# Kernel tuning notes

Measured on AMD Instinct MI355X. Metric: run time of the kernel, lower is better.

The kernel has to match this reference:

```python
"""Hybrid streaming encoder trunk: one inference step for two request groups sharing weights.

Layers alternate token mixers (layer i uses mixer i mod 2):
  even layers: differential attention (two softmax maps per head, learned lambda, rotary,
               block-causal chunk mask of CHUNK frames),
  odd layers : stick-breaking attention (sigmoid break probabilities, log-space stick products,
               strictly causal per frame, no positional encoding).
Each layer: x + W_out( silu(gate) * mixer(RMSNorm(x)) ), one combined input projection
[q | k | v | gate] per layer (Mamba-block style widened branch, no separate channel mixer).
Final RMSNorm.

Inputs:
  x_prompt (BATCH, SEQ, D_MODEL)        first SEQ frames of BATCH new streams, positions 0..SEQ-1
  x_sample (DEC_BATCH, DEC_SEQ, D_MODEL) next frames of running streams, positions PAST_LEN..
  cache_k  (DEPTH, DEC_BATCH, PAST_LEN, KV_WIDTH)  per-layer key rows of the past frames
  cache_v  (DEPTH, DEC_BATCH, PAST_LEN, KV_WIDTH)  per-layer value rows
  (even layers: key row = rotated [k1|k2] per head, (DIFF_HEADS, 2, DIFF_DH) flattened;
   value row = (DIFF_HEADS, 2*DIFF_DH) flattened. odd layers: (SB_HEADS, SB_DH) flattened.)
  weights: norm_w (DEPTH, D_MODEL), w_in (DEPTH, D_MODEL, IN_WIDTH), w_out (DEPTH, MIX_WIDTH, D_MODEL),
           diff_lambda (N_DIFF_LAYERS, 4, DIFF_DH) [lambda_q1, lambda_k1, lambda_q2, lambda_k2],
           diff_subln_w (N_DIFF_LAYERS, 2*DIFF_DH), final_norm_w (D_MODEL,)
Returns the tuple:
  (y_prompt     (BATCH, SEQ, D_MODEL),
   y_sample     (DEC_BATCH, DEC_SEQ, D_MODEL),
   new_k_prompt (DEPTH, BATCH, SEQ, KV_WIDTH),
   new_v_prompt (DEPTH, BATCH, SEQ, KV_WIDTH),
   new_k_sample (DEPTH, DEC_BATCH, DEC_SEQ, KV_WIDTH),
   new_v_sample (DEPTH, DEC_BATCH, DEC_SEQ, KV_WIDTH))
"""
import math, functools
import jax, jax.numpy as jnp
from jax import lax

D_MODEL = 1024
BATCH = 2
SEQ = 16384
DEPTH = 4
DEC_BATCH = 16
DEC_SEQ = 64
PAST_LEN = 2048

CHUNK = 64
QBLOCK = 128
KBLOCK = 128
MIX_WIDTH = D_MODEL
IN_WIDTH = 4 * MIX_WIDTH
DIFF_HEADS = 4
DIFF_DH = 128
SB_HEADS = 4
SB_DH = 256
KV_WIDTH = MIX_WIDTH
ROPE_THETA = 10000.0
EPS = 1e-6
NEG_INF = -1e30
N_DIFF_LAYERS = (DEPTH + 1) // 2


def _rmsnorm(x, g):
    xf = x.astype(jnp.float32)
    y = xf * lax.rsqrt(jnp.mean(xf * xf, axis=-1, keepdims=True) + EPS) * g.astype(jnp.float32)
    return y.astype(x.dtype)


def _rope(x, pos):
    half = x.shape[-1] // 2
    inv = ROPE_THETA ** (-jnp.arange(half, dtype=jnp.float32) / half)
    ang = pos.astype(jnp.float32)[:, None] * inv[None, :]
    cos = jnp.cos(ang)[None, :, None, :]
    sin = jnp.sin(ang)[None, :, None, :]
    xf = x.astype(jnp.float32)
    x1, x2 = xf[..., :half], xf[..., half:]
    return jnp.concatenate([x1 * cos - x2 * sin, x2 * cos + x1 * sin], axis=-1).astype(x.dtype)


def _rev_cumsum(x):
    S = x.shape[-1]
    nkb = -(-S // KBLOCK)
    pad = nkb * KBLOCK - S
    xp = jnp.pad(x, [(0, 0)] * (x.ndim - 1) + [(0, pad)])
    xb = xp.reshape(*x.shape[:-1], nkb, KBLOCK)
    ar = jnp.arange(KBLOCK)
    tri = (ar[:, None] >= ar[None, :]).astype(x.dtype)
    within = jnp.einsum('...nj,js->...ns', xb, tri, precision=lax.Precision.HIGHEST)
    tot = jnp.sum(xb, axis=-1)
    an = jnp.arange(nkb)
    btri = (an[:, None] > an[None, :]).astype(x.dtype)
    after = jnp.einsum('...m,mn->...n', tot, btri, precision=lax.Precision.HIGHEST)
    out = (within + after[..., None]).reshape(*x.shape[:-1], nkb * KBLOCK)
    return out[..., :S]


def _attend(block_fn, q, k_all, v_all, P):
    B, T = q.shape[0], q.shape[1]
    nb = T // QBLOCK if (T % QBLOCK == 0 and T > QBLOCK) else 1
    blk = T // nb
    outs = []
    for b in range(nb):
        end = P + (b + 1) * blk
        q_pos = P + b * blk + jnp.arange(blk, dtype=jnp.int32)
        k_pos = jnp.arange(end, dtype=jnp.int32)
        outs.append(block_fn(q[:, b * blk:(b + 1) * blk], q_pos,
                             k_all[:, :end], v_all[:, :end], k_pos))
    return outs[0] if nb == 1 else jnp.concatenate(outs, axis=1)


def _diff_block(q_blk, qpos_blk, k_all, v_all, kpos, lam):
    s = jnp.einsum('bqhmd,bkhmd->bhmqk', q_blk, k_all,
                   preferred_element_type=jnp.float32) * (DIFF_DH ** -0.5)
    visible = (kpos // CHUNK)[None, :] <= (qpos_blk // CHUNK)[:, None]
    s = jnp.where(visible, s, NEG_INF)
    p = jax.nn.softmax(s, axis=-1)
    w = p[:, :, 0] - lam * p[:, :, 1]
    return jnp.einsum('bhqk,bkhe->bqhe', w.astype(v_all.dtype), v_all)


def _sb_block(q_blk, qpos_blk, k_all, v_all, kpos):
    z = jnp.einsum('bqhd,bkhd->bhqk', q_blk, k_all,
                   preferred_element_type=jnp.float32) * (SB_DH ** -0.5)
    earlier = kpos[None, :] < qpos_blk[:, None]
    log_keep = jnp.where(earlier, jax.nn.log_sigmoid(-z), 0.0)
    a = jnp.where(earlier, jnp.exp(z + _rev_cumsum(log_keep)), 0.0)
    return jnp.einsum('bhqk,bkhd->bqhd', a.astype(v_all.dtype), v_all)


def _diff_mixer(h, past_k, past_v, w_in_l, w_out_l, lam_vecs, subln_w, lam_init):
    B, T, _ = h.shape
    P = 0 if past_k is None else past_k.shape[1]
    q_pos = P + jnp.arange(T, dtype=jnp.int32)
    q, k, v, g = jnp.split(h @ w_in_l, 4, axis=-1)
    q = _rope(q.reshape(B, T, 2 * DIFF_HEADS, DIFF_DH), q_pos).reshape(B, T, DIFF_HEADS, 2, DIFF_DH)
    k_rows = _rope(k.reshape(B, T, 2 * DIFF_HEADS, DIFF_DH), q_pos).reshape(B, T, KV_WIDTH)
    v_rows = v
    if past_k is None:
        k_all, v_all = k_rows, v_rows
    else:
        k_all = jnp.concatenate([past_k, k_rows], axis=1)
        v_all = jnp.concatenate([past_v, v_rows], axis=1)
    lf = lam_vecs.astype(jnp.float32)
    lam = jnp.exp(jnp.sum(lf[0] * lf[1])) - jnp.exp(jnp.sum(lf[2] * lf[3])) + lam_init
    block = functools.partial(_diff_block, lam=lam)
    o = _attend(block, q,
                k_all.reshape(B, P + T, DIFF_HEADS, 2, DIFF_DH),
                v_all.reshape(B, P + T, DIFF_HEADS, 2 * DIFF_DH), P)
    o = _rmsnorm(o, subln_w) * (1.0 - lam_init)
    o = o.reshape(B, T, MIX_WIDTH) * jax.nn.silu(g)
    return o @ w_out_l, k_rows, v_rows


def _sb_mixer(h, past_k, past_v, w_in_l, w_out_l):
    B, T, _ = h.shape
    P = 0 if past_k is None else past_k.shape[1]
    q, k_rows, v_rows, g = jnp.split(h @ w_in_l, 4, axis=-1)
    if past_k is None:
        k_all, v_all = k_rows, v_rows
    else:
        k_all = jnp.concatenate([past_k, k_rows], axis=1)
        v_all = jnp.concatenate([past_v, v_rows], axis=1)
    o = _attend(_sb_block, q.reshape(B, T, SB_HEADS, SB_DH),
                k_all.reshape(B, P + T, SB_HEADS, SB_DH),
                v_all.reshape(B, P + T, SB_HEADS, SB_DH), P)
    o = o.reshape(B, T, MIX_WIDTH) * jax.nn.silu(g)
    return o @ w_out_l, k_rows, v_rows


def setup_inputs(seed: int = 0) -> dict:
    key = jax.random.key(seed)
    ks = jax.random.split(key, 10)
    f32 = jnp.float32
    x_prompt = jax.random.normal(ks[0], (BATCH, SEQ, D_MODEL), f32)
    x_sample = jax.random.normal(ks[1], (DEC_BATCH, DEC_SEQ, D_MODEL), f32)
    cache_k = jax.random.normal(ks[2], (DEPTH, DEC_BATCH, PAST_LEN, KV_WIDTH), f32)
    cache_v = jax.random.normal(ks[3], (DEPTH, DEC_BATCH, PAST_LEN, KV_WIDTH), f32)
    norm_w = 1.0 + 0.01 * jax.random.normal(ks[4], (DEPTH, D_MODEL), f32)
    w_in = jax.random.normal(ks[5], (DEPTH, D_MODEL, IN_WIDTH), f32) * (D_MODEL ** -0.5)
    w_out = jax.random.normal(ks[6], (DEPTH, MIX_WIDTH, D_MODEL), f32) * (MIX_WIDTH ** -0.5)
    diff_lambda = 0.1 * jax.random.normal(ks[7], (N_DIFF_LAYERS, 4, DIFF_DH), f32)
    diff_subln_w = 1.0 + 0.01 * jax.random.normal(ks[8], (N_DIFF_LAYERS, 2 * DIFF_DH), f32)
    final_norm_w = 1.0 + 0.01 * jax.random.normal(ks[9], (D_MODEL,), f32)
    return {"x_prompt": x_prompt, "x_sample": x_sample, "cache_k": cache_k, "cache_v": cache_v,
            "norm_w": norm_w, "w_in": w_in, "w_out": w_out, "diff_lambda": diff_lambda,
            "diff_subln_w": diff_subln_w, "final_norm_w": final_norm_w}


def reference(x_prompt, x_sample, cache_k, cache_v, norm_w, w_in, w_out, diff_lambda,
              diff_subln_w, final_norm_w):
    yp, ys = x_prompt, x_sample
    kp_list, vp_list, ks_list, vs_list = [], [], [], []
    for i in range(DEPTH):
        hp = _rmsnorm(yp, norm_w[i])
        hs = _rmsnorm(ys, norm_w[i])
        if i % 2 == 0:
            j = i // 2
            lam_init = 0.8 - 0.6 * math.exp(-0.3 * i)
            mix = functools.partial(_diff_mixer, w_in_l=w_in[i], w_out_l=w_out[i],
                                    lam_vecs=diff_lambda[j], subln_w=diff_subln_w[j],
                                    lam_init=lam_init)
        else:
            mix = functools.partial(_sb_mixer, w_in_l=w_in[i], w_out_l=w_out[i])
        op, kp, vp = mix(hp, None, None)
        os_, ks_, vs_ = mix(hs, cache_k[i], cache_v[i])
        yp = yp + op
        ys = ys + os_
        kp_list.append(kp)
        vp_list.append(vp)
        ks_list.append(ks_)
        vs_list.append(vs_)
    y_prompt = _rmsnorm(yp, final_norm_w)
    y_sample = _rmsnorm(ys, final_norm_w)
    new_k_prompt = jnp.stack(kp_list, axis=0)
    new_v_prompt = jnp.stack(vp_list, axis=0)
    new_k_sample = jnp.stack(ks_list, axis=0)
    new_v_sample = jnp.stack(vs_list, axis=0)
    return (y_prompt, y_sample, new_k_prompt, new_v_prompt, new_k_sample, new_v_sample)
```

## Files before the change

kernel.hip:

```cpp
#include <hip/hip_runtime.h>
#include <cstdio>
#include <cstdint>

#ifndef MK_PER_PHASE
#define MK_PER_PHASE 0
#endif

constexpr int D = 1024, NBATCH = 2, SEQ = 16384, DEPTH = 4, DBATCH = 16, DSEQ = 64, PAST = 2048;
constexpr int MP = NBATCH * SEQ, MS = DBATCH * DSEQ, MTOT = MP + MS;
constexpr int NIN = 4 * D;
constexpr float EPS = 1e-6f;
constexpr size_t OY_P = 0, OY_S = OY_P + (size_t)MP * D, OK_P = OY_S + (size_t)MS * D, OV_P = OK_P + (size_t)DEPTH * MP * D,
                 OK_S = OV_P + (size_t)DEPTH * MP * D, OV_S = OK_S + (size_t)DEPTH * MS * D, O_END = OV_S + (size_t)DEPTH * MS * D;
constexpr size_t WS_CTL = 0, CTL_BYTES = 65536;
constexpr size_t WS_WIN = WS_CTL + CTL_BYTES;
constexpr size_t WS_WOUT = WS_WIN + (size_t)DEPTH * NIN * D * 2;
constexpr size_t WS_COS = WS_WOUT + (size_t)DEPTH * D * D * 2;
constexpr size_t WS_SIN = WS_COS + (size_t)SEQ * 64 * 4;
constexpr size_t WS_H = WS_SIN + (size_t)SEQ * 64 * 4;
constexpr size_t WS_QKVG = WS_H + (size_t)MTOT * D * 2;
constexpr size_t WS_Y = WS_QKVG + (size_t)MTOT * NIN * 2;
constexpr size_t WS_CK = WS_Y + (size_t)MTOT * D * 4;
constexpr size_t WS_CV = WS_CK + (size_t)DEPTH * DBATCH * PAST * D * 2;
constexpr size_t WS_END = WS_CV + (size_t)DEPTH * DBATCH * PAST * D * 2;
constexpr int CW_BAR = 0;
constexpr int CW_KM = 4096;
constexpr int CW_TMO = 4096 + 256;

typedef unsigned short bf16_t;
typedef short bf16x8 __attribute__((ext_vector_type(8)));
typedef short s16x4 __attribute__((ext_vector_type(4)));
typedef float f32x16 __attribute__((ext_vector_type(16)));
typedef float f32x4 __attribute__((ext_vector_type(4)));
typedef float f32x2 __attribute__((ext_vector_type(2)));
typedef unsigned u32x4 __attribute__((ext_vector_type(4)));
typedef unsigned u32x2 __attribute__((ext_vector_type(2)));
#define LAS __attribute__((address_space(3)))
#define GAS __attribute__((address_space(1)))
template <class T> __device__ __forceinline__ T* as_global(T* p) { return (T*)(GAS T*)p; }

__device__ __forceinline__ unsigned cvtpk(float lo, float hi) { unsigned r; asm volatile("v_cvt_pk_bf16_f32 %0, %1, %2" : "=v"(r) : "v"(lo), "v"(hi)); return r; }
__device__ __forceinline__ float bf_lo(unsigned w) { return __uint_as_float(w << 16); }
__device__ __forceinline__ float bf_hi(unsigned w) { return __uint_as_float(w & 0xffff0000u); }
__device__ __forceinline__ float bf2f(bf16_t b) { return __uint_as_float(((unsigned)b) << 16); }
__device__ __forceinline__ float wave_sum(float v) { for (int o = 32; o >= 1; o >>= 1) v += __shfl_xor(v, o); return v; }
__device__ __forceinline__ float wave_max(float v) { for (int o = 32; o >= 1; o >>= 1) v = fmaxf(v, __shfl_xor(v, o)); return v; }

#define XB_TMO      128
#define XB_XCNT(j)  (256  + 64 * (j))
#define XB_XSUB(j)  (1280 + 64 * (j))
#define XB_XGEN(j)  (2304 + 64 * (j))
#define XB_TOP      3328
#define XB_TOPGEN   3392
#define XCD_BAR_WORDS 3456
#define XB_SPIN_CAP (1u << 22)
__device__ __forceinline__ unsigned xb_ld(unsigned* p)              { return __hip_atomic_load(p, __ATOMIC_RELAXED, __HIP_MEMORY_SCOPE_AGENT); }
__device__ __forceinline__ unsigned xb_add(unsigned* p, unsigned v) { return __hip_atomic_fetch_add(p, v, __ATOMIC_RELAXED, __HIP_MEMORY_SCOPE_AGENT); }
__device__ __forceinline__ unsigned xb_xcc_id() { return (unsigned)__builtin_amdgcn_s_getreg((3 << 11) | 20) & 0xFu; }
#define XB_SPIN(cond, bar) do { unsigned _sp = 0; while (cond) { __builtin_amdgcn_s_sleep(1); \
    if ((++_sp & 255u) == 0u) { if (xb_ld(&(bar)[XB_TMO])) break; if (_sp > XB_SPIN_CAP) { atomicAdd(&(bar)[XB_TMO], 1u); break; } } } } while (0)
struct XcdBarrier { unsigned* bar; unsigned x; volatile LAS unsigned* st; };
__device__ __forceinline__ XcdBarrier xcd_barrier_post(unsigned* bar, volatile LAS unsigned* st) {
    XcdBarrier b; b.bar = bar; b.x = xb_xcc_id(); b.st = st;
    if (threadIdx.x == 0) (void)xb_add(&bar[XB_XCNT(b.x)], 1u);
    return b;
}
__device__ __forceinline__ void xcd_barrier_complete(unsigned* bar, unsigned x, unsigned& nloc, unsigned& nx) {
    const unsigned G = gridDim.x * gridDim.y * gridDim.z;
    unsigned sum, cnt, mine, sp = 0u;
    for (;;) {
        sum = 0u; cnt = 0u; mine = 0u;
#pragma unroll
        for (unsigned j = 0; j < 16; ++j) { const unsigned c = xb_ld(&bar[XB_XCNT(j)]); sum += c; cnt += (c > 0u) ? 1u : 0u; mine = (j == x) ? c : mine; }
        if (sum == G) break;
        __builtin_amdgcn_s_sleep(1);
        if ((++sp & 255u) == 0u) { if (xb_ld(&bar[XB_TMO])) break; if (sp > XB_SPIN_CAP) { atomicAdd(&bar[XB_TMO], 1u); break; } }
    }
    nloc = mine > 0u ? mine : 1u; nx = cnt > 0u ? cnt : 1u;
}
__device__ __forceinline__ void xcd_barrier(const XcdBarrier& b) {
    asm volatile("s_waitcnt vmcnt(0)" ::: "memory");
    __syncthreads();
    if (threadIdx.x == 0) {
        unsigned* bar = b.bar;
        __builtin_amdgcn_s_waitcnt(0);
        unsigned nloc = b.st[0], nx = b.st[1];
        if (nloc == 0u) { xcd_barrier_complete(bar, b.x, nloc, nx); b.st[0] = nloc; b.st[1] = nx; }
        const unsigned old = xb_add(&bar[XB_XSUB(b.x)], 1u);
        const unsigned gen = old / nloc;
        if (old + 1u == (gen + 1u) * nloc) {
            __builtin_amdgcn_fence(__ATOMIC_RELEASE, "agent");
            asm volatile("s_waitcnt vmcnt(0)" ::: "memory");
            const unsigned og = xb_add(&bar[XB_TOP], 1u);
            const unsigned tg = og / nx;
            if (og + 1u == (tg + 1u) * nx) xb_add(&bar[XB_TOPGEN], 1u);
            else XB_SPIN(xb_ld(&bar[XB_TOPGEN]) == tg, bar);
            __builtin_amdgcn_fence(__ATOMIC_ACQUIRE, "agent");
            xb_add(&bar[XB_XGEN(b.x)], 1u);
            asm volatile("s_waitcnt vmcnt(0)" ::: "memory");
        } else {
            XB_SPIN(xb_ld(&bar[XB_XGEN(b.x)]) == gen, bar);
            __builtin_amdgcn_fence(__ATOMIC_ACQUIRE, "agent");
            asm volatile("s_waitcnt vmcnt(0)" ::: "memory");
        }
    }
    __syncthreads();
}

namespace pg8 {
constexpr int BM = 256, BK = 64, HALF = 128, HTB = HALF * BK * 2, STAGE_BYTES = 8 * HTB, NXCD = 8, WGM = 8;
__host__ __device__ __forceinline__ int lds_byte(int r, int c) { const int st = (r >> 4) * 2 + (c >> 5), rr = r & 15, cc = c & 31, ob = rr * 64 + cc * 2; return st * 1024 + (ob ^ (((ob >> 9) & 1) << 5)); }
__host__ __device__ __forceinline__ void stage_rc(int b, int& R, int& C) { const int st = b / 1024, sb = b % 1024, swz = sb ^ (((sb >> 9) & 1) << 5); R = (st >> 1) * 16 + swz / 64; C = (st & 1) * 32 + (swz % 64) / 2; }
__host__ __device__ __forceinline__ int perm32(int rho) { const int n = rho >> 4, i = rho & 15; return 8 * (i >> 2) + 4 * n + (i & 3); }
struct Unit { int pm, pn; };
struct Gemm { const bf16_t* A; const bf16_t* Bt; int M, N, K; };
struct StaticOrder {
    int nM, nN, nwg, G, c;
    __host__ __device__ void init(int M, int N, int G_, int c_) { nM = M / BM; nN = N / BM; nwg = nM * nN; G = G_; c = c_; }
    __host__ __device__ bool next(int i, Unit& u) const {
        const long L = (long)i * G + c; if (L >= nwg) return false;
        int wgid = (int)L; { const int q = nwg / NXCD, r = nwg % NXCD, xcd = wgid % NXCD, off = wgid / NXCD; wgid = (xcd < r ? xcd * (q + 1) : r * (q + 1) + (xcd - r) * q) + off; }
        const int nig = WGM * nN, gid = wgid / nig, fm = gid * WGM, gsz = (nM - fm) < WGM ? (nM - fm) : WGM;
        u.pm = fm + ((wgid % nig) % gsz); u.pn = (wgid % nig) / gsz; return true;
    }
};

template <class Epi>
__device__ __forceinline__ void gemm_phase(LAS unsigned char* lds, const Gemm g, const StaticOrder& S, const Epi& E) {
    int tid = threadIdx.x; asm volatile("" : "+v"(tid));
    const int wid = __builtin_amdgcn_readfirstlane(tid >> 6), lane = tid & 63, wr = wid >> 2, wc = wid & 3, fr = lane & 15, fq = lane >> 4;
    const int K = g.K, nt = K / BK;
    unsigned voffA[2], voffB[2];
#pragma unroll
    for (int i = 0; i < 2; ++i) { int R, C; stage_rc(tid * 16 + i * 8192, R, C); const int Rb = Epi::brow(R);
        voffA[i] = (unsigned)(R * K + C) * 2u; voffB[i] = (unsigned)(Rb * K + C) * 2u; }
    const size_t kstep = (size_t)(BK * 2);
    const size_t hstep = (size_t)HALF * K * 2;
    const size_t hstepB = (size_t)Epi::BHROWS * K * 2;
    const size_t tstep = 2 * hstep;
    const unsigned ldsw = (unsigned)wid * 1024u;
    const int aoff = lds_byte(wr * 64 + fr, fq * 8), boff = lds_byte(wc * 32 + fr, fq * 8);
#define PG8_SA(b, h) (((b) * 2 + (h)) * HTB)
#define PG8_SB(b, h) ((4 + (b) * 2 + (h)) * HTB)
#define PG8_STAGE(bufoff, gbase, voff) do { _Pragma("unroll") for (int _i = 0; _i < 2; ++_i) \
        __builtin_amdgcn_global_load_lds((const unsigned*)((const char*)(gbase) + (voff)[_i]), (LAS unsigned*)(lds + (bufoff) + ldsw + _i * 8192), 16, 0, 0); } while (0)
#define PG8_LDA(dst, b, h) do { _Pragma("unroll") for (int m = 0; m < 4; ++m) _Pragma("unroll") for (int k = 0; k < 2; ++k) dst[m][k] = *(const LAS bf16x8*)(lds + PG8_SA(b, h) + aoff + m * 2048 + k * 1024); } while (0)
#define PG8_LDB(dst, b, h) do { _Pragma("unroll") for (int n = 0; n < 2; ++n) _Pragma("unroll") for (int k = 0; k < 2; ++k) dst[n][k] = *(const LAS bf16x8*)(lds + PG8_SB(b, h) + boff + n * 2048 + k * 1024); } while (0)
#define PG8_MMA(ai, bj, At, Bt) do { __builtin_amdgcn_s_setprio(1); _Pragma("unroll") for (int m = 0; m < 4; ++m) _Pragma("unroll") for (int n = 0; n < 2; ++n) _Pragma("unroll") for (int k = 0; k < 2; ++k) \
        acc[ai][bj][m][n] = __builtin_amdgcn_mfma_f32_16x16x32_bf16(Bt[n][k], At[m][k], acc[ai][bj][m][n], 0, 0, 0); __builtin_amdgcn_s_setprio(0); } while (0)
#define PG8_WAIT_V(n) asm volatile("s_waitcnt vmcnt(" #n ")" ::: "memory")
#define PG8_WAIT_L(n) asm volatile("s_waitcnt lgkmcnt(" #n ")" ::: "memory")
#define PG8_BAR __builtin_amdgcn_s_barrier()
#define PG8_SCHED __builtin_amdgcn_sched_barrier(0)
    Unit cur, nxt; int ui = 0;
    if (!S.next(0, cur)) return;
    f32x4 acc[2][2][4][2];
#pragma unroll
    for (int a = 0; a < 2; ++a)
#pragma unroll
        for (int b = 0; b < 2; ++b)
#pragma unroll
            for (int m = 0; m < 4; ++m)
#pragma unroll
                for (int n = 0; n < 2; ++n) acc[a][b][m][n] = (f32x4){0.f, 0.f, 0.f, 0.f};
    bf16x8 At[4][2], B0[2][2], B1[2][2];
    const char* cA = (const char*)g.A + (size_t)cur.pm * tstep; const char* cB = (const char*)g.Bt + (size_t)cur.pn * tstep;
    PG8_STAGE(PG8_SB(0, 0), cB, voffB); PG8_STAGE(PG8_SA(0, 0), cA, voffA); PG8_STAGE(PG8_SB(0, 1), cB + hstepB, voffB); PG8_STAGE(PG8_SA(0, 1), cA + hstep, voffA);
    if (wr == 1) PG8_BAR;
    PG8_WAIT_V(4); PG8_BAR;
    PG8_STAGE(PG8_SB(1, 0), cB + kstep, voffB); PG8_STAGE(PG8_SA(1, 0), cA + kstep, voffA); PG8_STAGE(PG8_SB(1, 1), cB + hstepB + kstep, voffB);
    PG8_WAIT_V(6); PG8_BAR;
    for (;;) {
        const bool has_next = S.next(ui + 1, nxt);
        const char* nA = has_next ? (const char*)g.A + (size_t)nxt.pm * tstep : cA; const char* nB = has_next ? (const char*)g.Bt + (size_t)nxt.pn * tstep : cB;
        for (int t = 0; t < nt; t += 2) {
            const bool last = (t == nt - 2);
            const char* a1 = cA + (size_t)(t + 1) * kstep;
            const char* a2 = last ? nA : cA + (size_t)(t + 2) * kstep; const char* b2 = last ? nB : cB + (size_t)(t + 2) * kstep;
            const char* a3 = a2 + kstep; const char* b3 = b2 + kstep;
            PG8_LDB(B0, 0, 0); PG8_SCHED; PG8_LDA(At, 0, 0); PG8_STAGE(PG8_SA(1, 1), a1 + hstep, voffA);
            PG8_WAIT_L(8); PG8_BAR; PG8_WAIT_L(0); PG8_MMA(0, 0, At, B0); PG8_BAR; PG8_SCHED;
            PG8_LDB(B1, 0, 1); PG8_STAGE(PG8_SB(0, 0), b2, voffB);
            PG8_BAR; PG8_WAIT_L(0); PG8_MMA(0, 1, At, B1); PG8_BAR;
            PG8_LDA(At, 0, 1); PG8_STAGE(PG8_SA(0, 0), a2, voffA);
            PG8_BAR; PG8_WAIT_L(0); PG8_MMA(1, 0, At, B0); PG8_BAR; PG8_SCHED;
            PG8_STAGE(PG8_SB(0, 1), b2 + hstepB, voffB);
            PG8_WAIT_V(6); PG8_BAR; PG8_MMA(1, 1, At, B1); PG8_BAR;
            PG8_LDB(B0, 1, 0); PG8_SCHED; PG8_LDA(At, 1, 0); PG8_STAGE(PG8_SA(0, 1), a2 + hstep, voffA);
            PG8_WAIT_L(8); PG8_BAR; PG8_WAIT_L(0); PG8_MMA(0, 0, At, B0); PG8_BAR; PG8_SCHED;
            PG8_LDB(B1, 1, 1); PG8_STAGE(PG8_SB(1, 0), b3, voffB);
            PG8_BAR; PG8_WAIT_L(0); PG8_MMA(0, 1, At, B1); PG8_BAR;
            PG8_LDA(At, 1, 1); PG8_STAGE(PG8_SA(1, 0), a3, voffA);
            PG8_BAR; PG8_WAIT_L(0); PG8_MMA(1, 0, At, B0); PG8_BAR; PG8_SCHED;
            PG8_STAGE(PG8_SB(1, 1), b3 + hstepB, voffB);
            PG8_WAIT_V(6); PG8_BAR; PG8_MMA(1, 1, At, B1); PG8_BAR;
        }
        E(acc, cur, wr, wc, fr, fq);
        if (!has_next) break;
#pragma unroll
        for (int a = 0; a < 2; ++a)
#pragma unroll
            for (int b = 0; b < 2; ++b)
#pragma unroll
                for (int m = 0; m < 4; ++m)
#pragma unroll
                    for (int n = 0; n < 2; ++n) acc[a][b][m][n] = (f32x4){0.f, 0.f, 0.f, 0.f};
        cur = nxt; cA = nA; cB = nB; ++ui;
    }
    PG8_WAIT_V(0);
    if (wr == 0) PG8_BAR;
    PG8_BAR;
#undef PG8_SA
#undef PG8_SB
#undef PG8_STAGE
#undef PG8_LDA
#undef PG8_LDB
#undef PG8_MMA
#undef PG8_WAIT_V
#undef PG8_WAIT_L
#undef PG8_BAR
#undef PG8_SCHED
}
}

struct EpiIn {
    static constexpr int BHROWS = 64;
    __host__ __device__ static __forceinline__ int brow(int R) { const int wc = R >> 5; return 128 * (wc >> 1) + 32 * (wc & 1) + pg8::perm32(R & 31); }
    bf16_t* qkvg; float* out; const float* cosT; int l;
    __device__ __forceinline__ void operator()(const f32x4 (&acc)[2][2][4][2], const pg8::Unit& u, int wr, int wc, int fr, int fq) const {
        float* ob = out; asm volatile("" : "+s"(ob)); ob = as_global(ob);
        const int rope = (l & 1) ^ 1;
        float* outk_p = ob + OK_P + (size_t)l * MP * D; float* outv_p = ob + OV_P + (size_t)l * MP * D;
        float* outk_s = ob + OK_S + (size_t)l * MS * D; float* outv_s = ob + OV_S + (size_t)l * MS * D;
        const float* sinT = cosT + (size_t)SEQ * 64;
        const int sec = u.pn >> 2, ct = (u.pn & 3) * 256 + 128 * (wc >> 1) + 32 * (wc & 1) + 8 * fq;
        const int row0 = u.pm * 256 + wr * 64 + fr;
        const bool prompt = u.pm < (MP / 256);
        const bool dof = (sec == 1) || (sec == 2);
        float* fo = (sec == 1) ? (prompt ? outk_p : outk_s - (size_t)MP * D) : (prompt ? outv_p : outv_s - (size_t)MP * D);
        const bool dorope = rope && sec < 2;
        const float qs = (!rope && sec == 0) ? 0.0625f : 1.0f;
        const int dcol = 32 * (wc & 1) + 8 * fq;
#pragma unroll
        for (int ai = 0; ai < 2; ++ai)
#pragma unroll
            for (int m = 0; m < 4; ++m) {
                const int row = row0 + ai * 128 + m * 16;
                f32x4 v[2][2];
#pragma unroll
                for (int bj = 0; bj < 2; ++bj)
#pragma unroll
                    for (int n = 0; n < 2; ++n) v[bj][n] = acc[ai][bj][m][n] * qs;
                if (dorope) {
                    const int pos = prompt ? (row & (SEQ - 1)) : PAST + ((row - MP) & (DSEQ - 1));
#pragma unroll
                    for (int n = 0; n < 2; ++n) {
                        const f32x4 c = *(const f32x4*)(cosT + (size_t)pos * 64 + dcol + 4 * n), s = *(const f32x4*)(sinT + (size_t)pos * 64 + dcol + 4 * n);
                        const f32x4 x1 = v[0][n], x2 = v[1][n];
                        v[0][n] = x1 * c - x2 * s; v[1][n] = x2 * c + x1 * s;
                    }
                }
                bf16_t* qp = qkvg + (size_t)row * NIN + sec * 1024 + ct;
#pragma unroll
                for (int bj = 0; bj < 2; ++bj) {
                    u32x4 w; w.x = cvtpk(v[bj][0][0], v[bj][0][1]); w.y = cvtpk(v[bj][0][2], v[bj][0][3]); w.z = cvtpk(v[bj][1][0], v[bj][1][1]); w.w = cvtpk(v[bj][1][2], v[bj][1][3]);
                    *(u32x4*)(qp + bj * 64) = w;
                }
                if (dof) {
                    GAS float* fp = (GAS float*)(fo + (size_t)row * D + ct);
#pragma unroll
                    for (int bj = 0; bj < 2; ++bj) { *(GAS f32x4*)(fp + bj * 64) = v[bj][0]; *(GAS f32x4*)(fp + bj * 64 + 4) = v[bj][1]; }
                }
            }
    }
};
struct EpiOut {
    static constexpr int BHROWS = 128;
    __host__ __device__ static __forceinline__ int brow(int R) { return R; }
    const float* yin_p; const float* yin_s; float* yout;
    __device__ __forceinline__ void operator()(const f32x4 (&acc)[2][2][4][2], const pg8::Unit& u, int wr, int wc, int fr, int fq) const {
        const int row0 = u.pm * 256 + wr * 64 + fr, col0 = u.pn * 256 + wc * 32 + 4 * fq;
        const float* yi = (u.pm < (MP / 256)) ? yin_p : yin_s;
#pragma unroll
        for (int ai = 0; ai < 2; ++ai)
#pragma unroll
            for (int m = 0; m < 4; ++m) { const size_t ro = (size_t)(row0 + ai * 128 + m * 16) * D + col0;
#pragma unroll
                for (int bj = 0; bj < 2; ++bj)
#pragma unroll
                    for (int n = 0; n < 2; ++n) *(f32x4*)(yout + ro + bj * 128 + n * 16) = *(const f32x4*)(yi + ro + bj * 128 + n * 16) + acc[ai][bj][m][n]; }
    }
};

constexpr int NW = 8, NTHR = 512;
constexpr int LDS_MAIN = 131072, LDS_SCR = LDS_MAIN, LDS_SCR_BYTES = 8 * 512, LDS_MISC = LDS_SCR + LDS_SCR_BYTES, LDS_BYTES = LDS_MISC + 256;

__device__ __forceinline__ int ltid() { int t = threadIdx.x; asm volatile("" : "+v"(t)); return t; }
__device__ __forceinline__ void norm_phase(const float* xp, const float* xs  , const float* g, bf16_t* hb, float* op, float* os  , int mode) {
    const int tid = ltid(), lane = tid & 63, wid = tid >> 6;
    f32x4 gw[4];
#pragma unroll
    for (int i = 0; i < 2; ++i) { gw[2 * i] = *(const f32x4*)(g + i * 512 + lane * 8); gw[2 * i + 1] = *(const f32x4*)(g + i * 512 + lane * 8 + 4); }
    for (int row = blockIdx.x * NW + wid; row < MTOT; row += gridDim.x * NW) {
        const float* x = (row < MP ? xp : xs) + (size_t)row * D;
        f32x4 v[4];
#pragma unroll
        for (int i = 0; i < 2; ++i) { v[2 * i] = *(const f32x4*)(x + i * 512 + lane * 8); v[2 * i + 1] = *(const f32x4*)(x + i * 512 + lane * 8 + 4); }
        float s = 0.f;
#pragma unroll
        for (int i = 0; i < 4; ++i) s += v[i][0] * v[i][0] + v[i][1] * v[i][1] + v[i][2] * v[i][2] + v[i][3] * v[i][3];
        s = wave_sum(s);
        const float r = 1.0f / sqrtf(s * (1.0f / D) + EPS);
#pragma unroll
        for (int i = 0; i < 4; ++i) v[i] = v[i] * r * gw[i];
        if (mode == 0) {
#pragma unroll
            for (int i = 0; i < 2; ++i) { u32x4 w; w.x = cvtpk(v[2 * i][0], v[2 * i][1]); w.y = cvtpk(v[2 * i][2], v[2 * i][3]); w.z = cvtpk(v[2 * i + 1][0], v[2 * i + 1][1]); w.w = cvtpk(v[2 * i + 1][2], v[2 * i + 1][3]);
                *(u32x4*)(hb + (size_t)row * D + i * 512 + lane * 8) = w; }
        } else {
            float* o = (row < MP ? op : os) + (size_t)row * D;
#pragma unroll
            for (int i = 0; i < 2; ++i) { *(f32x4*)(o + i * 512 + lane * 8) = v[2 * i]; *(f32x4*)(o + i * 512 + lane * 8 + 4) = v[2 * i + 1]; }
        }
    }
}
__device__ __forceinline__ void transpose_weights(const float* W, bf16_t* Wt, int N, int nmat, LAS float* sm) {
    const int tid = ltid();
    const int tilesN = N / 64, tilesK = D / 128, per = tilesN * tilesK, total = per * nmat;
    for (int t = blockIdx.x; t < total; t += gridDim.x) {
        const int mat = t / per, tt = t % per, tk = tt / tilesN, tn = tt % tilesN;
        const float* src = W + (size_t)mat * D * N + (size_t)(tk * 128) * N + tn * 64;
        __syncthreads();
#pragma unroll
        for (int p = 0; p < 4; ++p) { const int r = p * 32 + (tid >> 4), c = (tid & 15) * 4; *(LAS f32x4*)(sm + r * 68 + c) = *(const f32x4*)(src + (size_t)r * N + c); }
        __syncthreads();
        const int n = tid & 63, kc = tid >> 6;
        unsigned w[8];
#pragma unroll
        for (int i = 0; i < 8; ++i) w[i] = cvtpk(sm[(kc * 16 + 2 * i) * 68 + n], sm[(kc * 16 + 2 * i + 1) * 68 + n]);
        bf16_t* dst = Wt + (size_t)mat * N * D + (size_t)(tn * 64 + n) * D + tk * 128 + kc * 16;
        *(u32x4*)dst = (u32x4){w[0], w[1], w[2], w[3]}; *(u32x4*)(dst + 8) = (u32x4){w[4], w[5], w[6], w[7]};
    }
    __syncthreads();
}
__device__ __forceinline__ void convert_bf16(const float* src, bf16_t* dst, size_t n) {
    const size_t stride = (size_t)gridDim.x * NTHR * 8;
    const int tid = ltid();
    for (size_t i = ((size_t)blockIdx.x * NTHR + tid) * 8; i < n; i += stride) {
        const f32x4 a = __builtin_nontemporal_load((const f32x4*)(src + i)), b = __builtin_nontemporal_load((const f32x4*)(src + i + 4));
        u32x4 w; w.x = cvtpk(a[0], a[1]); w.y = cvtpk(a[2], a[3]); w.z = cvtpk(b[0], b[1]); w.w = cvtpk(b[2], b[3]);
        *(u32x4*)(dst + i) = w;
    }
}
__device__ __forceinline__ void rope_table(float* cosT, float* sinT) {
    const int tid = ltid();
    for (int i = blockIdx.x * NTHR + tid; i < SEQ * 64; i += gridDim.x * NTHR) {
        const int pos = i >> 6, d = i & 63;
        const float inv = (float)pow(10000.0, -(double)d / 64.0);
        const float ang = (float)pos * inv;
        cosT[i] = (float)cos((double)ang); sinT[i] = (float)sin((double)ang);
    }
}


namespace att {
constexpr int KBUF = 32768, VBUF = 32768, LV0 = 65536;
__device__ __forceinline__ int swap23(int k) { return (k & ~0xC) | ((k & 4) << 1) | ((k & 8) >> 1); }
__device__ __forceinline__ int v_rd_base(int lane) { return ((lane & 3) << 3) | (((lane >> 2) & 3) << 6) | (((lane >> 4) & 1) << 5) | (((lane >> 5) & 1) << 8); }
constexpr int v_rd_off(int d0, int ks, int half) { return d0 * 512 + ks * 8192 + half * 4096; }
__device__ __forceinline__ int crow(int r, int hi) { return (r & 3) + 8 * (r >> 2) + 4 * hi; }
#define SBAR() __builtin_amdgcn_sched_barrier(0)
#define WGBAR() do { asm volatile("" ::: "memory"); __builtin_amdgcn_s_barrier(); asm volatile("" ::: "memory"); } while (0)
#define GLDS(gp, lp) __builtin_amdgcn_global_load_lds((const unsigned*)(gp), (LAS unsigned*)(lp), 16, 0, 0)
#define PK4(P, B_, OUT) do { unsigned a0 = cvtpk(P[B_+0], P[B_+1]), a1 = cvtpk(P[B_+2], P[B_+3]);                          \
        unsigned b0 = cvtpk(P[B_+4], P[B_+5]), b1 = cvtpk(P[B_+6], P[B_+7]);                                             \
        auto r0 = __builtin_amdgcn_permlane32_swap(a0, b0, false, false); auto r1 = __builtin_amdgcn_permlane32_swap(a1, b1, false, false); \
        u32x4 w = {r0[0], r1[0], r0[1], r1[1]}; OUT = *reinterpret_cast<bf16x8*>(&w); } while (0)
#define TRRD(dst, addr, off) asm volatile("ds_read_b64_tr_b16 %0, %1 offset:%2" : "=&v"(dst) : "v"(addr), "i"(off) : "memory")
#define PV_D0(o_, vb, d0) do { s16x4 l0, l1, l2, l3, h0, h1, h2, h3; constexpr int b_ = v_rd_off(d0, 0, 0);   \
        TRRD(l0, vb, b_); TRRD(h0, vb, b_ + 4096); TRRD(l1, vb, b_ + 8192); TRRD(h1, vb, b_ + 12288); TRRD(l2, vb, b_ + 16384); TRRD(h2, vb, b_ + 20480); TRRD(l3, vb, b_ + 24576); TRRD(h3, vb, b_ + 28672); \
        asm volatile("s_waitcnt lgkmcnt(0)" ::: "memory"); SBAR();             \
        o_ = __builtin_amdgcn_mfma_f32_32x32x16_bf16(pa0, (bf16x8){l0[0], l0[1], l0[2], l0[3], h0[0], h0[1], h0[2], h0[3]}, o_, 0, 0, 0);   \
        o_ = __builtin_amdgcn_mfma_f32_32x32x16_bf16(pa1, (bf16x8){l1[0], l1[1], l1[2], l1[3], h1[0], h1[1], h1[2], h1[3]}, o_, 0, 0, 0);   \
        o_ = __builtin_amdgcn_mfma_f32_32x32x16_bf16(pa2, (bf16x8){l2[0], l2[1], l2[2], l2[3], h2[0], h2[1], h2[2], h2[3]}, o_, 0, 0, 0);   \
        o_ = __builtin_amdgcn_mfma_f32_32x32x16_bf16(pa3, (bf16x8){l3[0], l3[1], l3[2], l3[3], h3[0], h3[1], h3[2], h3[3]}, o_, 0, 0, 0); } while (0)

struct KVSrc { const char* k0; const char* k1; unsigned vd0, vd1; int stride0, stride1, nsplit; };
__device__ __forceinline__ void kv_tile(const KVSrc& s, int j, const char*& kt, const char*& vt, int& strideB) {
    const bool first = j < s.nsplit;
    strideB = first ? s.stride0 : s.stride1;
    const size_t off = (size_t)(first ? j : j - s.nsplit) * 64 * strideB;
    kt = (first ? s.k0 : s.k1) + off; vt = kt + (first ? s.vd0 : s.vd1);
}
__device__ __forceinline__ void issue_V(LAS unsigned char* lds, int buf, const char* vt, int strideB, int wid, int lane) {
    const int kV = swap23(8 * wid + ((lane & 31) >> 2));
    const char* src = vt + (size_t)kV * strideB + (lane >> 5) * 64 + (lane & 3) * 16;
    LAS unsigned char* dst = lds + LV0 + buf * VBUF + wid * 4096;
#pragma unroll
    for (int jj = 0; jj < 4; ++jj) GLDS(src + jj * 128, dst + jj * 1024);
}

struct DItem { const bf16_t* q; KVSrc kv; int nt_lo, nt_hi; bf16_t* o; };
__device__ __forceinline__ void issue_K2(LAS unsigned char* lds, int buf, const char* kt, int strideB, int wid, int lane) {
    const int map = wid >> 2, jrow = wid & 3, rowL = 4 * jrow + (lane >> 4);
    const char* src = kt + (size_t)rowL * strideB + map * 256 + (((lane & 15) ^ rowL) << 4);
    LAS unsigned char* dst = lds + buf * KBUF + map * 16384 + jrow * 1024;
#pragma unroll
    for (int jj = 0; jj < 4; ++jj) GLDS(src + (size_t)jj * 16 * strideB, dst + jj * 4096);
}
constexpr float DSCALE = 0.08838834764831845f, DC2 = 1.4426950408889634f * DSCALE, DTHR = 6.f;

__device__ __forceinline__ void diff_item(const DItem& it, LAS unsigned char* lds, float lam, float post, const float* subw) {
    int tid = threadIdx.x; asm volatile("" : "+v"(tid));
    const int wid = __builtin_amdgcn_readfirstlane(tid >> 6), lane = tid & 63, r32 = lane & 31, hi = lane >> 5;
    const int grp = wid >> 2, wq = wid & 3;
    const int ntw = (wq < 2) ? it.nt_lo : it.nt_hi, NT = it.nt_lo > it.nt_hi ? it.nt_lo : it.nt_hi;
    LAS float* ws = (LAS float*)(lds + LDS_SCR) + wid * 64; LAS float* li_l = ws; LAS float* al_l = ws + 32;
    bf16x8 qr[8];
    if (ntw > 0) { const bf16_t* qp = it.q + (size_t)(wq * 32 + r32) * NIN + grp * 128 + hi * 8;
#pragma unroll
        for (int d0 = 0; d0 < 8; ++d0) qr[d0] = *(const bf16x8*)(qp + d0 * 16); }
    else {
#pragma unroll
        for (int d0 = 0; d0 < 8; ++d0) qr[d0] = (bf16x8){0, 0, 0, 0, 0, 0, 0, 0}; }
    f32x16 o[8];
#pragma unroll
    for (int d0 = 0; d0 < 8; ++d0) o[d0] = f32x16{};
    float m_reg = -1e30f, l_reg = 0.f;
    bf16x8 pa0 = {}, pa1 = {}, pa2 = {}, pa3 = {};
    const int xh = (r32 >> 1) & 7;
    LAS unsigned char* krd = lds + grp * 16384 + r32 * 256 + ((hi ^ (r32 & 1)) << 4);
    const int vb0 = (int)(uintptr_t)(lds + LV0) + v_rd_base(lane);
    const char* kt; const char* vt; int sB;
#define ISSUE_K(t_) do { kv_tile(it.kv, (t_), kt, vt, sB); issue_K2(lds, (t_) & 1, kt, sB, wid, lane); } while (0)
#define ISSUE_V(t_) do { kv_tile(it.kv, (t_), kt, vt, sB); issue_V(lds, (t_) & 1, vt, sB, wid, lane); } while (0)
#define WAIT_BAR(issued) do { if (issued) asm volatile("s_waitcnt vmcnt(4)" ::: "memory"); else asm volatile("s_waitcnt vmcnt(0)" ::: "memory"); WGBAR(); } while (0)
    ISSUE_K(0); ISSUE_V(0);
    asm volatile("s_waitcnt vmcnt(0)" ::: "memory"); WGBAR();
    if (grp == 1) { const bool is = 1 < NT; if (is) ISSUE_K(1); WAIT_BAR(is); }
    for (int t = 0; t < NT; ++t) {
        const bool isx = t + 1 < NT;
        if (isx) { if (grp == 0) ISSUE_K(t + 1); else ISSUE_V(t + 1); }
        if (t < ntw) {
            f32x16 p0 = f32x16{}, p1 = f32x16{};
            LAS unsigned char* kb = krd + (t & 1) * KBUF;
#pragma unroll
            for (int d0 = 0; d0 < 8; ++d0) { LAS unsigned char* a = kb + ((d0 ^ xh) << 5);
                const bf16x8 b0 = *(const LAS bf16x8*)a, b1 = *(const LAS bf16x8*)(a + 8192);
                p0 = __builtin_amdgcn_mfma_f32_32x32x16_bf16(b0, qr[d0], p0, 0, 0, 0);
                p1 = __builtin_amdgcn_mfma_f32_32x32x16_bf16(b1, qr[d0], p1, 0, 0, 0); }
            float pmax = p0[0];
#pragma unroll
            for (int r = 1; r < 16; ++r) pmax = fmaxf(pmax, p0[r]);
#pragma unroll
            for (int r = 0; r < 16; ++r) pmax = fmaxf(pmax, p1[r]);
            { auto rr = __builtin_amdgcn_permlane32_swap(__float_as_uint(pmax), __float_as_uint(pmax), false, false);
              pmax = fmaxf(__uint_as_float(rr[0]), __uint_as_float(rr[1])); }
            float mn, alpha;
            if (__builtin_expect(__all((pmax - m_reg) * DSCALE <= DTHR), 1)) { mn = m_reg; alpha = 1.f; }
            else { mn = fmaxf(m_reg, pmax); alpha = __builtin_amdgcn_exp2f((m_reg - mn) * DC2); m_reg = mn; }
            const float mnL = -mn * DC2;
            float ps = 0.f;
#pragma unroll
            for (int r = 0; r < 16; ++r) { p0[r] = __builtin_amdgcn_exp2f(fmaf(p0[r], DC2, mnL)); ps += p0[r]; }
#pragma unroll
            for (int r = 0; r < 16; ++r) { p1[r] = __builtin_amdgcn_exp2f(fmaf(p1[r], DC2, mnL)); ps += p1[r]; }
            { auto rr = __builtin_amdgcn_permlane32_swap(__float_as_uint(ps), __float_as_uint(ps), false, false);
              ps = __uint_as_float(rr[0]) + __uint_as_float(rr[1]); }
            l_reg = l_reg * alpha + ps;
            PK4(p0, 0, pa0); PK4(p0, 8, pa1); PK4(p1, 0, pa2); PK4(p1, 8, pa3);
            if (__any(alpha < 1.f)) {
                if (hi == 0) al_l[r32] = alpha;
                asm volatile("s_waitcnt lgkmcnt(0)" ::: "memory");
#pragma unroll
                for (int r = 0; r < 16; ++r) { const float a = al_l[crow(r, hi)];
#pragma unroll
                    for (int d0 = 0; d0 < 8; ++d0) o[d0][r] *= a; }
            }
        }
        WAIT_BAR(isx);
        const bool isy = (grp == 0) ? (t + 1 < NT) : (t + 2 < NT);
        if (isy) { if (grp == 0) ISSUE_V(t + 1); else ISSUE_K(t + 2); }
        if (t < ntw) {
            const int vb = vb0 + (t & 1) * VBUF;
            PV_D0(o[0], vb, 0); PV_D0(o[1], vb, 1); PV_D0(o[2], vb, 2); PV_D0(o[3], vb, 3);
            PV_D0(o[4], vb, 4); PV_D0(o[5], vb, 5); PV_D0(o[6], vb, 6); PV_D0(o[7], vb, 7);
        }
        WAIT_BAR(isy);
    }
    if (grp == 0) WGBAR();
#undef ISSUE_K
#undef ISSUE_V
    const bool active = ntw > 0;
    if (active) {
        if (hi == 0) li_l[r32] = (grp == 0 ? 1.f : -lam) / l_reg;
        asm volatile("s_waitcnt lgkmcnt(0)" ::: "memory");
#pragma unroll
        for (int r = 0; r < 16; ++r) { const float a = li_l[crow(r, hi)];
#pragma unroll
            for (int d0 = 0; d0 < 8; ++d0) o[d0][r] *= a; }
        if (grp == 1) {
#pragma unroll
            for (int r = 0; r < 16; ++r) { LAS float* xp = (LAS float*)(lds + (wq * 32 + crow(r, hi)) * 1024) + r32;
#pragma unroll
                for (int d0 = 0; d0 < 8; ++d0) xp[d0 * 32] = o[d0][r]; }
        }
    }
    asm volatile("s_waitcnt lgkmcnt(0)" ::: "memory"); WGBAR();
    if (active && grp == 0) {
        float sw[8];
#pragma unroll
        for (int d0 = 0; d0 < 8; ++d0) sw[d0] = subw[d0 * 32 + r32] * post;
#pragma unroll
        for (int r = 0; r < 16; ++r) {
            const int row = wq * 32 + crow(r, hi);
            LAS float* xp = (LAS float*)(lds + row * 1024) + r32;
            float ssq = 0.f;
#pragma unroll
            for (int d0 = 0; d0 < 8; ++d0) { o[d0][r] += xp[d0 * 32]; ssq += o[d0][r] * o[d0][r]; }
#pragma unroll
            for (int sh = 1; sh < 32; sh <<= 1) ssq += __shfl_xor(ssq, sh);
            const float rs = 1.0f / sqrtf(ssq * (1.0f / 256.0f) + EPS);
            const bf16_t* gp = it.q + 3072 + (size_t)row * NIN + r32;
            bf16_t* op = it.o + (size_t)row * D + r32;
#pragma unroll
            for (int d0 = 0; d0 < 8; ++d0) {
                const float gv = bf2f(gp[d0 * 32]);
                const float val = o[d0][r] * rs * sw[d0] * gv / (1.0f + __expf(-gv));
                const float vn = __shfl_xor(val, 1);
                if ((r32 & 1) == 0) *(unsigned*)(op + d0 * 32) = cvtpk(val, vn);
            }
        }
    }
    asm volatile("s_waitcnt vmcnt(0) lgkmcnt(0)" ::: "memory"); WGBAR();
}

struct SItem { const bf16_t* q; KVSrc kv; int P0, nrows, jstart; bf16_t* o; };
__device__ __forceinline__ void issue_K1(LAS unsigned char* lds, int buf, const char* kt, int strideB, int wid, int lane) {
    const int rowL = 2 * wid + (lane >> 5);
    const char* src = kt + (size_t)rowL * strideB + (((lane & 31) ^ rowL) << 4);
    LAS unsigned char* dst = lds + buf * KBUF + wid * 1024;
#pragma unroll
    for (int jj = 0; jj < 4; ++jj) GLDS(src + (size_t)jj * 16 * strideB, dst + jj * 8192);
}
constexpr float LOG2E = 1.4426950408889634f, LN2 = 0.6931471805599453f;

#define SB_HALF(HALF_, PA, PB) do {                                                                                                                   \
        f32x16 z = f32x16{};                                                                                                                        \
        _Pragma("unroll") for (int d0 = 0; d0 < 16; ++d0) { const bf16x8 kf = *(const LAS bf16x8*)(kb + ((d0 ^ xh) << 5) + (HALF_) * 16384);         \
            z = __builtin_amdgcn_mfma_f32_32x32x16_bf16(kf, qr[d0], z, 0, 0, 0); }                                                                  \
        float L[16];                                                                                                                                \
        _Pragma("unroll") for (int r = 0; r < 16; ++r) { const float t_ = __builtin_amdgcn_exp2f(-fabsf(z[r]) * LOG2E);                               \
            L[r] = -(fmaxf(z[r], 0.f) + LN2 * __builtin_amdgcn_logf(1.0f + t_));                                                                    \
            if (diag && (32 * (HALF_) + crow(r, hi)) >= lim) L[r] = 0.f; }                                                                           \
        float Te[4], To[4];                                                                                                                         \
        _Pragma("unroll") for (int i = 0; i < 4; ++i) { L[4 * i + 2] += L[4 * i + 3]; L[4 * i + 1] += L[4 * i + 2]; L[4 * i] += L[4 * i + 1];       \
            auto rr = __builtin_amdgcn_permlane32_swap(__float_as_uint(L[4 * i]), __float_as_uint(L[4 * i]), false, false);                          \
            Te[i] = __uint_as_float(rr[0]); To[i] = __uint_as_float(rr[1]); }                                                                        \
        float run = C;                                                                                                                              \
        _Pragma("unroll") for (int i = 3; i >= 0; --i) { const float eo = run; run += To[i]; const float ee = run; run += Te[i];                    \
            const float off = hi ? eo : ee;                                                                                                         \
            _Pragma("unroll") for (int e = 0; e < 4; ++e) { const int r = 4 * i + e;                                                                  \
                float a = __builtin_amdgcn_exp2f((z[r] + L[r] + off) * LOG2E);                                                                      \
                if (diag && (32 * (HALF_) + crow(r, hi)) >= lim) a = 0.f;                                                                            \
                z[r] = a; } }                                                                                                                       \
        C = run;                                                                                                                                    \
        PK4(z, 0, PA); PK4(z, 8, PB);                                                                                                               \
    } while (0)

__device__ __forceinline__ void sb_item(const SItem& it, LAS unsigned char* lds) {
    int tid = threadIdx.x; asm volatile("" : "+v"(tid));
    const int wid = __builtin_amdgcn_readfirstlane(tid >> 6), lane = tid & 63, r32 = lane & 31, hi = lane >> 5;
    const int dh = wid >> 2, wq = wid & 3;
    const bool active = wq * 32 < it.nrows;
    volatile LAS unsigned* flags = (volatile LAS unsigned*)(lds + LDS_MISC + 64);
    bf16x8 qr[16];
    if (active) { const bf16_t* qp = it.q + (size_t)(wq * 32 + r32) * NIN + hi * 8;
#pragma unroll
        for (int d0 = 0; d0 < 16; ++d0) qr[d0] = *(const bf16x8*)(qp + d0 * 16); }
    else {
#pragma unroll
        for (int d0 = 0; d0 < 16; ++d0) qr[d0] = (bf16x8){0, 0, 0, 0, 0, 0, 0, 0}; }
    f32x16 o[4];
#pragma unroll
    for (int dd = 0; dd < 4; ++dd) o[dd] = f32x16{};
    float C = 0.f;
    const int P0w = it.P0 + 32 * wq, jw = P0w >> 6, lim = (P0w & 63) + r32;
    const int xh = (r32 >> 1) & 7;
    LAS unsigned char* krd = lds + r32 * 512 + ((hi ^ (r32 & 1)) << 4);
    const int vb0 = (int)(uintptr_t)(lds + LV0) + v_rd_base(lane) + dh * 4 * 512;
    const char* kt; const char* vt; int sB;
    bool done = !active;
    kv_tile(it.kv, it.jstart, kt, vt, sB); issue_K1(lds, 0, kt, sB, wid, lane); issue_V(lds, 0, vt, sB, wid, lane);
    asm volatile("s_waitcnt vmcnt(0)" ::: "memory"); WGBAR();
    for (int itn = 0;; ++itn) {
        const int j = it.jstart - itn, b = itn & 1;
        if (j > 0) { kv_tile(it.kv, j - 1, kt, vt, sB); issue_K1(lds, b ^ 1, kt, sB, wid, lane); issue_V(lds, b ^ 1, vt, sB, wid, lane); }
        if (!done && j <= jw) {
            const bool diag = (j == jw);
            LAS unsigned char* kb = krd + b * KBUF;
            bf16x8 pa0, pa1, pa2, pa3;
            SB_HALF(1, pa2, pa3);
            SB_HALF(0, pa0, pa1);
            const int vb = vb0 + b * VBUF;
            PV_D0(o[0], vb, 0); PV_D0(o[1], vb, 1); PV_D0(o[2], vb, 2); PV_D0(o[3], vb, 3);
            if (__all(C <= -104.f)) done = true;
        }
        if (lane == 0) flags[b * 8 + wid] = done ? 1u : 0u;
        asm volatile("s_waitcnt vmcnt(0) lgkmcnt(0)" ::: "memory"); WGBAR();
        if (j == 0) break;
        const unsigned f = (lane < 8) ? flags[b * 8 + lane] : 1u;
        if (!__any(f == 0u)) break;
    }
    asm volatile("s_waitcnt vmcnt(0) lgkmcnt(0)" ::: "memory"); WGBAR();
    if (active) {
#pragma unroll
        for (int r = 0; r < 16; ++r) {
            const int row = wq * 32 + crow(r, hi);
            const bf16_t* gp = it.q + 3072 + (size_t)row * NIN + dh * 128 + r32;
            bf16_t* op = it.o + (size_t)row * D + dh * 128 + r32;
#pragma unroll
            for (int dd = 0; dd < 4; ++dd) {
                const float gv = bf2f(gp[dd * 32]);
                const float val = o[dd][r] * gv / (1.0f + __expf(-gv));
                const float vn = __shfl_xor(val, 1);
                if ((r32 & 1) == 0) *(unsigned*)(op + dd * 32) = cvtpk(val, vn);
            }
        }
    }
}
}

#define CAS __attribute__((address_space(4)))
#define KARGS() const CAS unsigned char* kp_ = (const CAS unsigned char*)__builtin_amdgcn_kernarg_segment_ptr(); asm volatile("" : "+s"(kp_))
#define KIN(i) as_global(*(const float* const CAS*)(kp_ + 8 * (i)))
#define KOUT() as_global(*(float* const CAS*)(kp_ + 80))
#define KWS() as_global(*(unsigned char* const CAS*)(kp_ + 88))
__global__ void __launch_bounds__(NTHR, 2) fwd(const float* in0, const float* in1, const float* in2, const float* in3, const float* in4, const float* in5, const float* in6,
                                               const float* in7, const float* in8, const float* in9, float* out_, unsigned char* ws_, int ph_lo, int ph_hi) {
    extern __shared__ __attribute__((aligned(16))) unsigned char lds_raw[];
    LAS unsigned char* lds = (LAS unsigned char*)lds_raw;
    const int G = gridDim.x, bx = blockIdx.x;
    volatile LAS unsigned* misc = (volatile LAS unsigned*)(lds + LDS_MISC);
    if (threadIdx.x < 64) misc[threadIdx.x] = 0u;
    __syncthreads();
    XcdBarrier bar; bar.x = 0; bar.st = misc;
    { KARGS(); bar.bar = (unsigned*)(KWS() + WS_CTL) + CW_BAR; }
    if (!MK_PER_PHASE) bar = xcd_barrier_post(bar.bar, misc);
#define GRID_BAR() do { if (!MK_PER_PHASE) xcd_barrier(bar); } while (0)
    int lo, hi_; { KARGS(); lo = *(const int CAS*)(kp_ + 96); hi_ = *(const int CAS*)(kp_ + 100); }
#define IN(k) (lo <= (k) && (k) < hi_)
#define PHASE_PTRS() \
    KARGS(); unsigned char* ws = KWS(); \
    unsigned* ctl = (unsigned*)(ws + WS_CTL); (void)ctl; \
    bf16_t* H = (bf16_t*)(ws + WS_H); bf16_t* QKVG = (bf16_t*)(ws + WS_QKVG); float* Y = (float*)(ws + WS_Y); (void)H; (void)QKVG; (void)Y; \
    float* out = KOUT(); (void)out;
    if (IN(0)) {
        PHASE_PTRS();
        transpose_weights(KIN(5), (bf16_t*)(ws + WS_WIN), NIN, DEPTH, (LAS float*)lds);
        transpose_weights(KIN(6), (bf16_t*)(ws + WS_WOUT), D, DEPTH, (LAS float*)lds);
        rope_table((float*)(ws + WS_COS), (float*)(ws + WS_SIN));
        convert_bf16(KIN(2), (bf16_t*)(ws + WS_CK), (size_t)DEPTH * DBATCH * PAST * D);
        convert_bf16(KIN(3), (bf16_t*)(ws + WS_CV), (size_t)DEPTH * DBATCH * PAST * D);
        norm_phase(KIN(0), KIN(1) - (size_t)MP * D, KIN(4), H, nullptr, nullptr, 0);
        GRID_BAR();
    }
    for (int l = 0; l < DEPTH; ++l) {
        const int pb = 1 + 4 * l;
        const bool even = (l & 1) == 0;
        if (IN(pb)) {
            PHASE_PTRS();
            bf16_t* WIN = (bf16_t*)(ws + WS_WIN); float* COS = (float*)(ws + WS_COS);
            pg8::Gemm g{H, WIN + (size_t)l * NIN * D, MTOT, NIN, D}; pg8::StaticOrder S; S.init(MTOT, NIN, G, bx);
            EpiIn E{QKVG, out, COS, l};
#ifndef NO_GIN
            pg8::gemm_phase<EpiIn>(lds, g, S, E);
#endif
            GRID_BAR();
        }
        if (IN(pb + 1)) {
            PHASE_PTRS();
            bf16_t* CK = (bf16_t*)(ws + WS_CK);
            if (even) {
                const int lane = ltid() & 63;
                const float* lf = KIN(7) + (size_t)(l >> 1) * 4 * 128;
                const float s1 = wave_sum(lf[lane] * lf[128 + lane] + lf[64 + lane] * lf[192 + lane]);
                const float s2 = wave_sum(lf[256 + lane] * lf[384 + lane] + lf[320 + lane] * lf[448 + lane]);
                const float lam_init = (l == 0) ? 0.2f : 0.47071301834358406f;
                const float lam = __expf(s1) - __expf(s2) + lam_init;
                const float* subw = KIN(8) + (size_t)(l >> 1) * 256;
                for (int id = bx; id < 576; id += G) {
                    if (id < 512) {
                        const int bh = id & 7, pi = id >> 3, b = bh >> 2, h = bh & 3;
                        for (int pass = 0; pass < 2; ++pass) {
                            const int x = pass == 0 ? 127 - pi : pi;
                            const size_t row0 = (size_t)b * SEQ + (size_t)x * 128;
                            att::DItem it;
                            it.q = QKVG + row0 * NIN + h * 256;
                            it.kv.k0 = (const char*)(QKVG + (size_t)b * SEQ * NIN + 1024 + h * 256); it.kv.k1 = it.kv.k0; it.kv.vd0 = 2048u; it.kv.vd1 = 2048u;
                            it.kv.stride0 = NIN * 2; it.kv.stride1 = NIN * 2; it.kv.nsplit = 1 << 30;
                            it.nt_lo = 2 * x + 1; it.nt_hi = 2 * x + 2;
                            it.o = H + row0 * D + h * 256;
#ifndef NO_DIFF
                            att::diff_item(it, lds, lam, 1.0f - lam_init, subw);
#endif
                        }
                    } else {
                        const int s = id - 512, sb = s >> 2, h = s & 3;
                        const size_t row0 = (size_t)MP + (size_t)sb * DSEQ;
                        att::DItem it;
                        it.q = QKVG + row0 * NIN + h * 256;
                        it.kv.k0 = (const char*)(CK + ((size_t)(l * DBATCH + sb) * PAST) * D + h * 256); it.kv.vd0 = (unsigned)(WS_CV - WS_CK);
                        it.kv.stride0 = D * 2; it.kv.nsplit = PAST / 64;
                        it.kv.k1 = (const char*)(QKVG + row0 * NIN + 1024 + h * 256); it.kv.vd1 = 2048u; it.kv.stride1 = NIN * 2;
                        it.nt_lo = PAST / 64 + 1; it.nt_hi = 0;
                        it.o = H + row0 * D + h * 256;
#ifndef NO_DIFF
                        att::diff_item(it, lds, lam, 1.0f - lam_init, subw);
#endif
                    }
                }
            } else {
                for (int id = bx; id < 1088; id += G) {
                    const bool pr = id < 1024;
                    const int bh = id & 7, x = id >> 3, s = id - 1024;
                    const int b = bh >> 2, h = pr ? (bh & 3) : (s & 3), sb = s >> 2;
                    const size_t row0 = pr ? (size_t)b * SEQ + (size_t)x * 128 : (size_t)MP + (size_t)sb * DSEQ;
                    const size_t krow = pr ? (size_t)b * SEQ : row0;
                    const bf16_t* knew = QKVG + krow * NIN + 1024 + h * 256;
                    const size_t coff = ((size_t)(l * DBATCH + sb) * PAST) * D + h * 256;
                    att::SItem it;
                    it.q = QKVG + row0 * NIN + h * 256;
                    it.kv.k1 = (const char*)knew; it.kv.vd1 = 2048u; it.kv.stride1 = NIN * 2;
                    it.kv.k0 = pr ? (const char*)knew : (const char*)(CK + coff); it.kv.vd0 = pr ? 2048u : (unsigned)(WS_CV - WS_CK);
                    it.kv.stride0 = pr ? NIN * 2 : D * 2; it.kv.nsplit = pr ? (1 << 30) : PAST / 64;
                    it.P0 = pr ? x * 128 : PAST; it.nrows = pr ? 128 : DSEQ; it.jstart = pr ? 2 * x + 1 : PAST / 64;
                    it.o = H + row0 * D + h * 256;
#ifndef NO_SB
                    att::sb_item(it, lds);
#endif
                }
            }
            GRID_BAR();
        }
        if (IN(pb + 2)) {
            PHASE_PTRS();
            bf16_t* WOUT = (bf16_t*)(ws + WS_WOUT);
            pg8::Gemm g{H, WOUT + (size_t)l * D * D, MTOT, D, D}; pg8::StaticOrder S; S.init(MTOT, D, G, bx);
            EpiOut E{l == 0 ? KIN(0) : Y, l == 0 ? KIN(1) - (size_t)MP * D : Y, Y};
#ifndef NO_GOUT
            pg8::gemm_phase<EpiOut>(lds, g, S, E);
#endif
            GRID_BAR();
        }
        if (IN(pb + 3)) {
            PHASE_PTRS();
            if (l < DEPTH - 1) { norm_phase(Y, Y, KIN(4) + (size_t)(l + 1) * D, H, nullptr, nullptr, 0); GRID_BAR(); }
            else norm_phase(Y, Y, KIN(9), nullptr, out + OY_P, out + OY_S - (size_t)MP * D, 1);
        }
    }
#undef IN
#undef GRID_BAR
}

extern "C" void kernel_launch(void* const* d_in, const int* in_sizes, int n_in, void* d_out, int out_size, void* d_ws, size_t ws_size, hipStream_t stream) {
    static int grid = 0;
    if (grid == 0) {
        if (n_in != 10 || (size_t)out_size != O_END || ws_size < WS_END) { fprintf(stderr, "kernel_launch: unexpected shapes (n_in %d out %d ws %zu, want 10 / %zu / >= %zu)\n", n_in, out_size, ws_size, (size_t)O_END, (size_t)WS_END); grid = -1; return; }
        int dev = 0, cus = 0, per_cu = 0;
        if (hipGetDevice(&dev) != hipSuccess || hipDeviceGetAttribute(&cus, hipDeviceAttributeMultiprocessorCount, dev) != hipSuccess) { grid = -1; return; }
        if (hipFuncSetAttribute((const void*)fwd, hipFuncAttributeMaxDynamicSharedMemorySize, LDS_BYTES) != hipSuccess) { fprintf(stderr, "kernel_launch: hipFuncSetAttribute failed\n"); grid = -1; return; }
        if (hipOccupancyMaxActiveBlocksPerMultiprocessor(&per_cu, (const void*)fwd, NTHR, LDS_BYTES) != hipSuccess || per_cu < 1) { fprintf(stderr, "kernel_launch: occupancy query says %d blocks per CU\n", per_cu); }
        (void)hipGetLastError();
        grid = cus;
    }
    if (grid < 0) return;
    (void)hipMemsetAsync((char*)d_ws + WS_CTL, 0, CTL_BYTES, stream);
    const float* in[10];
    for (int i = 0; i < 10; ++i) in[i] = (const float*)d_in[i];
#if MK_PER_PHASE
    for (int p = 0; p < 17; ++p) hipLaunchKernelGGL(fwd, dim3(grid), dim3(NTHR), LDS_BYTES, stream, in[0], in[1], in[2], in[3], in[4], in[5], in[6], in[7], in[8], in[9], (float*)d_out, (unsigned char*)d_ws, p, p + 1);
#else
    hipLaunchKernelGGL(fwd, dim3(grid), dim3(NTHR), LDS_BYTES, stream, in[0], in[1], in[2], in[3], in[4], in[5], in[6], in[7], in[8], in[9], (float*)d_out, (unsigned char*)d_ws, 0, 17);
#endif
}
```

Baseline: 7.246 ms.

## Interleave attention DMA with MFMA, balance diff items, specialize GEMM shapes

```diff
diff --git a/kernel.hip b/kernel.hip
--- a/kernel.hip
+++ b/kernel.hip
@@ -43,8 +43,11 @@
 __device__ __forceinline__ float bf_lo(unsigned w) { return __uint_as_float(w << 16); }
 __device__ __forceinline__ float bf_hi(unsigned w) { return __uint_as_float(w & 0xffff0000u); }
 __device__ __forceinline__ float bf2f(bf16_t b) { return __uint_as_float(((unsigned)b) << 16); }
-__device__ __forceinline__ float wave_sum(float v) { for (int o = 32; o >= 1; o >>= 1) v += __shfl_xor(v, o); return v; }
-__device__ __forceinline__ float wave_max(float v) { for (int o = 32; o >= 1; o >>= 1) v = fmaxf(v, __shfl_xor(v, o)); return v; }
+template <int M> __device__ __forceinline__ float xor_lane(float v) { return __int_as_float(__builtin_amdgcn_ds_swizzle(__float_as_int(v), (M << 10) | 0x1f)); }
+__device__ __forceinline__ float wave_sum(float v) {
+    v += xor_lane<1>(v); v += xor_lane<2>(v); v += xor_lane<4>(v); v += xor_lane<8>(v); v += xor_lane<16>(v);
+    auto rr = __builtin_amdgcn_permlane32_swap(__float_as_uint(v), __float_as_uint(v), false, false); return __uint_as_float(rr[0]) + __uint_as_float(rr[1]); }
+__device__ __forceinline__ float half_sum(float v) { v += xor_lane<1>(v); v += xor_lane<2>(v); v += xor_lane<4>(v); v += xor_lane<8>(v); v += xor_lane<16>(v); return v; }
 
 #define XB_TMO      128
 #define XB_XCNT(j)  (256  + 64 * (j))
@@ -113,10 +116,11 @@
 __host__ __device__ __forceinline__ void stage_rc(int b, int& R, int& C) { const int st = b / 1024, sb = b % 1024, swz = sb ^ (((sb >> 9) & 1) << 5); R = (st >> 1) * 16 + swz / 64; C = (st & 1) * 32 + (swz % 64) / 2; }
 __host__ __device__ __forceinline__ int perm32(int rho) { const int n = rho >> 4, i = rho & 15; return 8 * (i >> 2) + 4 * n + (i & 3); }
 struct Unit { int pm, pn; };
-struct Gemm { const bf16_t* A; const bf16_t* Bt; int M, N, K; };
-struct StaticOrder {
-    int nM, nN, nwg, G, c;
-    __host__ __device__ void init(int M, int N, int G_, int c_) { nM = M / BM; nN = N / BM; nwg = nM * nN; G = G_; c = c_; }
+struct Gemm { const bf16_t* A; const bf16_t* Bt; };
+template <int M_, int N_> struct StaticOrder {
+    static constexpr int nM = M_ / BM, nN = N_ / BM, nwg = nM * nN;
+    int G, c;
+    __host__ __device__ void init(int G_, int c_) { G = G_; c = c_; }
     __host__ __device__ bool next(int i, Unit& u) const {
         const long L = (long)i * G + c; if (L >= nwg) return false;
         int wgid = (int)L; { const int q = nwg / NXCD, r = nwg % NXCD, xcd = wgid % NXCD, off = wgid / NXCD; wgid = (xcd < r ? xcd * (q + 1) : r * (q + 1) + (xcd - r) * q) + off; }
@@ -125,19 +129,19 @@
     }
 };
 
-template <class Epi>
-__device__ __forceinline__ void gemm_phase(LAS unsigned char* lds, const Gemm g, const StaticOrder& S, const Epi& E) {
+template <class Epi, int M_, int N_, int K_>
+__device__ __forceinline__ void gemm_phase(LAS unsigned char* lds, const Gemm g, const StaticOrder<M_, N_>& S, const Epi& E) {
     int tid = threadIdx.x; asm volatile("" : "+v"(tid));
     const int wid = __builtin_amdgcn_readfirstlane(tid >> 6), lane = tid & 63, wr = wid >> 2, wc = wid & 3, fr = lane & 15, fq = lane >> 4;
-    const int K = g.K, nt = K / BK;
+    constexpr int K = K_, nt = K / BK;
     unsigned voffA[2], voffB[2];
 #pragma unroll
     for (int i = 0; i < 2; ++i) { int R, C; stage_rc(tid * 16 + i * 8192, R, C); const int Rb = Epi::brow(R);
         voffA[i] = (unsigned)(R * K + C) * 2u; voffB[i] = (unsigned)(Rb * K + C) * 2u; }
-    const size_t kstep = (size_t)(BK * 2);
-    const size_t hstep = (size_t)HALF * K * 2;
-    const size_t hstepB = (size_t)Epi::BHROWS * K * 2;
-    const size_t tstep = 2 * hstep;
+    constexpr size_t kstep = (size_t)(BK * 2);
+    constexpr size_t hstep = (size_t)HALF * K * 2;
+    constexpr size_t hstepB = (size_t)Epi::BHROWS * K * 2;
+    constexpr size_t tstep = 2 * hstep;
     const unsigned ldsw = (unsigned)wid * 1024u;
     const int aoff = lds_byte(wr * 64 + fr, fq * 8), boff = lds_byte(wc * 32 + fr, fq * 8);
 #define PG8_SA(b, h) (((b) * 2 + (h)) * HTB)
@@ -269,7 +273,7 @@
                 if (dof) {
                     GAS float* fp = (GAS float*)(fo + (size_t)row * D + ct);
 #pragma unroll
-                    for (int bj = 0; bj < 2; ++bj) { *(GAS f32x4*)(fp + bj * 64) = v[bj][0]; *(GAS f32x4*)(fp + bj * 64 + 4) = v[bj][1]; }
+                    for (int bj = 0; bj < 2; ++bj) { __builtin_nontemporal_store(v[bj][0], (GAS f32x4*)(fp + bj * 64)); __builtin_nontemporal_store(v[bj][1], (GAS f32x4*)(fp + bj * 64 + 4)); }
                 }
             }
     }
@@ -320,7 +324,7 @@
         } else {
             float* o = (row < MP ? op : os) + (size_t)row * D;
 #pragma unroll
-            for (int i = 0; i < 2; ++i) { *(f32x4*)(o + i * 512 + lane * 8) = v[2 * i]; *(f32x4*)(o + i * 512 + lane * 8 + 4) = v[2 * i + 1]; }
+            for (int i = 0; i < 2; ++i) { __builtin_nontemporal_store(v[2 * i], (f32x4*)(o + i * 512 + lane * 8)); __builtin_nontemporal_store(v[2 * i + 1], (f32x4*)(o + i * 512 + lane * 8 + 4)); }
         }
     }
 }
@@ -349,7 +353,7 @@
     for (size_t i = ((size_t)blockIdx.x * NTHR + tid) * 8; i < n; i += stride) {
         const f32x4 a = __builtin_nontemporal_load((const f32x4*)(src + i)), b = __builtin_nontemporal_load((const f32x4*)(src + i + 4));
         u32x4 w; w.x = cvtpk(a[0], a[1]); w.y = cvtpk(a[2], a[3]); w.z = cvtpk(b[0], b[1]); w.w = cvtpk(b[2], b[3]);
-        *(u32x4*)(dst + i) = w;
+        __builtin_nontemporal_store(w, (u32x4*)(dst + i));
     }
 }
 __device__ __forceinline__ void rope_table(float* cosT, float* sinT) {
@@ -377,14 +381,16 @@
         auto r0 = __builtin_amdgcn_permlane32_swap(a0, b0, false, false); auto r1 = __builtin_amdgcn_permlane32_swap(a1, b1, false, false); \
         u32x4 w = {r0[0], r1[0], r0[1], r1[1]}; OUT = *reinterpret_cast<bf16x8*>(&w); } while (0)
 #define TRRD(dst, addr, off) asm volatile("ds_read_b64_tr_b16 %0, %1 offset:%2" : "=&v"(dst) : "v"(addr), "i"(off) : "memory")
-#define PV_D0(o_, vb, d0) do { s16x4 l0, l1, l2, l3, h0, h1, h2, h3; constexpr int b_ = v_rd_off(d0, 0, 0);   \
-        TRRD(l0, vb, b_); TRRD(h0, vb, b_ + 4096); TRRD(l1, vb, b_ + 8192); TRRD(h1, vb, b_ + 12288); TRRD(l2, vb, b_ + 16384); TRRD(h2, vb, b_ + 20480); TRRD(l3, vb, b_ + 24576); TRRD(h3, vb, b_ + 28672); \
-        asm volatile("s_waitcnt lgkmcnt(0)" ::: "memory"); SBAR();             \
-        o_ = __builtin_amdgcn_mfma_f32_32x32x16_bf16(pa0, (bf16x8){l0[0], l0[1], l0[2], l0[3], h0[0], h0[1], h0[2], h0[3]}, o_, 0, 0, 0);   \
-        o_ = __builtin_amdgcn_mfma_f32_32x32x16_bf16(pa1, (bf16x8){l1[0], l1[1], l1[2], l1[3], h1[0], h1[1], h1[2], h1[3]}, o_, 0, 0, 0);   \
-        o_ = __builtin_amdgcn_mfma_f32_32x32x16_bf16(pa2, (bf16x8){l2[0], l2[1], l2[2], l2[3], h2[0], h2[1], h2[2], h2[3]}, o_, 0, 0, 0);   \
-        o_ = __builtin_amdgcn_mfma_f32_32x32x16_bf16(pa3, (bf16x8){l3[0], l3[1], l3[2], l3[3], h3[0], h3[1], h3[2], h3[3]}, o_, 0, 0, 0); } while (0)
-
+#define PV_DECL() s16x4 Al0, Al1, Al2, Al3, Ah0, Ah1, Ah2, Ah3, Bl0, Bl1, Bl2, Bl3, Bh0, Bh1, Bh2, Bh3
+#define PV_LOAD(S_, vb, d0) do { constexpr int b_ = v_rd_off(d0, 0, 0);   \
+        TRRD(S_##l0, vb, b_); TRRD(S_##h0, vb, b_ + 4096); TRRD(S_##l1, vb, b_ + 8192); TRRD(S_##h1, vb, b_ + 12288); \
+        TRRD(S_##l2, vb, b_ + 16384); TRRD(S_##h2, vb, b_ + 20480); TRRD(S_##l3, vb, b_ + 24576); TRRD(S_##h3, vb, b_ + 28672); } while (0)
+#define PV_MMA(o_, S_) do {             \
+        o_ = __builtin_amdgcn_mfma_f32_32x32x16_bf16(pa0, (bf16x8){S_##l0[0], S_##l0[1], S_##l0[2], S_##l0[3], S_##h0[0], S_##h0[1], S_##h0[2], S_##h0[3]}, o_, 0, 0, 0);   \
+        o_ = __builtin_amdgcn_mfma_f32_32x32x16_bf16(pa1, (bf16x8){S_##l1[0], S_##l1[1], S_##l1[2], S_##l1[3], S_##h1[0], S_##h1[1], S_##h1[2], S_##h1[3]}, o_, 0, 0, 0);   \
+        o_ = __builtin_amdgcn_mfma_f32_32x32x16_bf16(pa2, (bf16x8){S_##l2[0], S_##l2[1], S_##l2[2], S_##l2[3], S_##h2[0], S_##h2[1], S_##h2[2], S_##h2[3]}, o_, 0, 0, 0);   \
+        o_ = __builtin_amdgcn_mfma_f32_32x32x16_bf16(pa3, (bf16x8){S_##l3[0], S_##l3[1], S_##l3[2], S_##l3[3], S_##h3[0], S_##h3[1], S_##h3[2], S_##h3[3]}, o_, 0, 0, 0); } while (0)
+#define LGKM(n) do { asm volatile("s_waitcnt lgkmcnt(" #n ")" ::: "memory"); SBAR(); } while (0)
 struct KVSrc { const char* k0; const char* k1; unsigned vd0, vd1; int stride0, stride1, nsplit; };
 __device__ __forceinline__ void kv_tile(const KVSrc& s, int j, const char*& kt, const char*& vt, int& strideB) {
     const bool first = j < s.nsplit;
@@ -408,6 +414,14 @@
 #pragma unroll
     for (int jj = 0; jj < 4; ++jj) GLDS(src + (size_t)jj * 16 * strideB, dst + jj * 4096);
 }
+struct Dma { const char* src; LAS unsigned char* dst; int sstep, dstep; };
+__device__ __forceinline__ Dma dma_K2(LAS unsigned char* lds, int buf, const char* kt, int strideB, int wid, int lane) {
+    const int map = wid >> 2, jrow = wid & 3, rowL = 4 * jrow + (lane >> 4);
+    Dma d; d.src = kt + (size_t)rowL * strideB + map * 256 + (((lane & 15) ^ rowL) << 4); d.dst = lds + buf * KBUF + map * 16384 + jrow * 1024; d.sstep = 16 * strideB; d.dstep = 4096; return d; }
+__device__ __forceinline__ Dma dma_V(LAS unsigned char* lds, int buf, const char* vt, int strideB, int wid, int lane) {
+    const int kV = swap23(8 * wid + ((lane & 31) >> 2));
+    Dma d; d.src = vt + (size_t)kV * strideB + (lane >> 5) * 64 + (lane & 3) * 16; d.dst = lds + LV0 + buf * VBUF + wid * 4096; d.sstep = 128; d.dstep = 1024; return d; }
+#define DMA_PIECE(d_, jj) GLDS((d_).src + (size_t)(jj) * (d_).sstep, (d_).dst + (jj) * (d_).dstep)
 constexpr float DSCALE = 0.08838834764831845f, DC2 = 1.4426950408889634f * DSCALE, DTHR = 6.f;
 
 __device__ __forceinline__ void diff_item(const DItem& it, LAS unsigned char* lds, float lam, float post, const float* subw) {
@@ -440,15 +454,31 @@
     if (grp == 1) { const bool is = 1 < NT; if (is) ISSUE_K(1); WAIT_BAR(is); }
     for (int t = 0; t < NT; ++t) {
         const bool isx = t + 1 < NT;
-        if (isx) { if (grp == 0) ISSUE_K(t + 1); else ISSUE_V(t + 1); }
+        Dma dx; dx.src = nullptr; dx.dst = lds; dx.sstep = 0; dx.dstep = 0;
+        if (isx) { kv_tile(it.kv, t + 1, kt, vt, sB); dx = (grp == 0) ? dma_K2(lds, (t + 1) & 1, kt, sB, wid, lane) : dma_V(lds, (t + 1) & 1, vt, sB, wid, lane); }
+        if (t >= ntw && isx) { DMA_PIECE(dx, 0); DMA_PIECE(dx, 1); DMA_PIECE(dx, 2); DMA_PIECE(dx, 3); }
         if (t < ntw) {
             f32x16 p0 = f32x16{}, p1 = f32x16{};
             LAS unsigned char* kb = krd + (t & 1) * KBUF;
-#pragma unroll
-            for (int d0 = 0; d0 < 8; ++d0) { LAS unsigned char* a = kb + ((d0 ^ xh) << 5);
-                const bf16x8 b0 = *(const LAS bf16x8*)a, b1 = *(const LAS bf16x8*)(a + 8192);
-                p0 = __builtin_amdgcn_mfma_f32_32x32x16_bf16(b0, qr[d0], p0, 0, 0, 0);
-                p1 = __builtin_amdgcn_mfma_f32_32x32x16_bf16(b1, qr[d0], p1, 0, 0, 0); }
+            __builtin_amdgcn_s_setprio(2);
+            {
+                const int kbv = (int)(uintptr_t)kb;
+                bf16x8 KA0, KA1, KB0, KB1;
+#define KRD2(S_, d0) do { const int a_ = kbv + ((((d0) ^ xh)) << 5); asm volatile("ds_read_b128 %0, %2\n\tds_read_b128 %1, %2 offset:8192" : "=&v"(S_##0), "=&v"(S_##1) : "v"(a_) : "memory"); } while (0)
+#define QKMMA(S_, d0) do { p0 = __builtin_amdgcn_mfma_f32_32x32x16_bf16(S_##0, qr[d0], p0, 0, 0, 0); p1 = __builtin_amdgcn_mfma_f32_32x32x16_bf16(S_##1, qr[d0], p1, 0, 0, 0); } while (0)
+                KRD2(KA, 0);
+                KRD2(KB, 1); LGKM(2); QKMMA(KA, 0);
+                KRD2(KA, 2); LGKM(2); QKMMA(KB, 1); if (isx) DMA_PIECE(dx, 0);
+                KRD2(KB, 3); LGKM(2); QKMMA(KA, 2);
+                KRD2(KA, 4); LGKM(2); QKMMA(KB, 3); if (isx) DMA_PIECE(dx, 1);
+                KRD2(KB, 5); LGKM(2); QKMMA(KA, 4);
+                KRD2(KA, 6); LGKM(2); QKMMA(KB, 5); if (isx) DMA_PIECE(dx, 2);
+                KRD2(KB, 7); LGKM(2); QKMMA(KA, 6);
+                LGKM(0); QKMMA(KB, 7); if (isx) DMA_PIECE(dx, 3);
+#undef KRD2
+#undef QKMMA
+            }
+            __builtin_amdgcn_s_setprio(0);
             float pmax = p0[0];
 #pragma unroll
             for (int r = 1; r < 16; ++r) pmax = fmaxf(pmax, p0[r]);
@@ -480,11 +510,23 @@
         }
         WAIT_BAR(isx);
         const bool isy = (grp == 0) ? (t + 1 < NT) : (t + 2 < NT);
-        if (isy) { if (grp == 0) ISSUE_V(t + 1); else ISSUE_K(t + 2); }
+        Dma dy; dy.src = nullptr; dy.dst = lds; dy.sstep = 0; dy.dstep = 0;
+        if (isy) { if (grp == 0) { kv_tile(it.kv, t + 1, kt, vt, sB); dy = dma_V(lds, (t + 1) & 1, vt, sB, wid, lane); } else { kv_tile(it.kv, t + 2, kt, vt, sB); dy = dma_K2(lds, t & 1, kt, sB, wid, lane); } }
+        if (t >= ntw && isy) { DMA_PIECE(dy, 0); DMA_PIECE(dy, 1); DMA_PIECE(dy, 2); DMA_PIECE(dy, 3); }
         if (t < ntw) {
             const int vb = vb0 + (t & 1) * VBUF;
-            PV_D0(o[0], vb, 0); PV_D0(o[1], vb, 1); PV_D0(o[2], vb, 2); PV_D0(o[3], vb, 3);
-            PV_D0(o[4], vb, 4); PV_D0(o[5], vb, 5); PV_D0(o[6], vb, 6); PV_D0(o[7], vb, 7);
+            __builtin_amdgcn_s_setprio(1);
+            PV_DECL();
+            PV_LOAD(A, vb, 0);
+            PV_LOAD(B, vb, 1); LGKM(8); PV_MMA(o[0], A); if (isy) DMA_PIECE(dy, 0);
+            PV_LOAD(A, vb, 2); LGKM(8); PV_MMA(o[1], B);
+            PV_LOAD(B, vb, 3); LGKM(8); PV_MMA(o[2], A); if (isy) DMA_PIECE(dy, 1);
+            PV_LOAD(A, vb, 4); LGKM(8); PV_MMA(o[3], B);
+            PV_LOAD(B, vb, 5); LGKM(8); PV_MMA(o[4], A); if (isy) DMA_PIECE(dy, 2);
+            PV_LOAD(A, vb, 6); LGKM(8); PV_MMA(o[5], B);
+            PV_LOAD(B, vb, 7); LGKM(8); PV_MMA(o[6], A); if (isy) DMA_PIECE(dy, 3);
+            LGKM(0); PV_MMA(o[7], B);
+            __builtin_amdgcn_s_setprio(0);
         }
         WAIT_BAR(isy);
     }
@@ -518,8 +560,7 @@
             float ssq = 0.f;
 #pragma unroll
             for (int d0 = 0; d0 < 8; ++d0) { o[d0][r] += xp[d0 * 32]; ssq += o[d0][r] * o[d0][r]; }
-#pragma unroll
-            for (int sh = 1; sh < 32; sh <<= 1) ssq += __shfl_xor(ssq, sh);
+            ssq = half_sum(ssq);
             const float rs = 1.0f / sqrtf(ssq * (1.0f / 256.0f) + EPS);
             const bf16_t* gp = it.q + 3072 + (size_t)row * NIN + r32;
             bf16_t* op = it.o + (size_t)row * D + r32;
@@ -527,7 +568,7 @@
             for (int d0 = 0; d0 < 8; ++d0) {
                 const float gv = bf2f(gp[d0 * 32]);
                 const float val = o[d0][r] * rs * sw[d0] * gv / (1.0f + __expf(-gv));
-                const float vn = __shfl_xor(val, 1);
+                const float vn = xor_lane<1>(val);
                 if ((r32 & 1) == 0) *(unsigned*)(op + d0 * 32) = cvtpk(val, vn);
             }
         }
@@ -603,7 +644,12 @@
             SB_HALF(1, pa2, pa3);
             SB_HALF(0, pa0, pa1);
             const int vb = vb0 + b * VBUF;
-            PV_D0(o[0], vb, 0); PV_D0(o[1], vb, 1); PV_D0(o[2], vb, 2); PV_D0(o[3], vb, 3);
+            PV_DECL();
+            PV_LOAD(A, vb, 0);
+            PV_LOAD(B, vb, 1); LGKM(8); PV_MMA(o[0], A);
+            PV_LOAD(A, vb, 2); LGKM(8); PV_MMA(o[1], B);
+            PV_LOAD(B, vb, 3); LGKM(8); PV_MMA(o[2], A);
+            LGKM(0); PV_MMA(o[3], B);
             if (__all(C <= -104.f)) done = true;
         }
         if (lane == 0) flags[b * 8 + wid] = done ? 1u : 0u;
@@ -623,13 +669,30 @@
             for (int dd = 0; dd < 4; ++dd) {
                 const float gv = bf2f(gp[dd * 32]);
                 const float val = o[dd][r] * gv / (1.0f + __expf(-gv));
-                const float vn = __shfl_xor(val, 1);
+                const float vn = xor_lane<1>(val);
                 if ((r32 & 1) == 0) *(unsigned*)(op + dd * 32) = cvtpk(val, vn);
             }
         }
     }
 }
 }
+
+struct DSched { unsigned char it[32][8]; unsigned char n[32]; };
+constexpr DSched make_dsched() {
+    DSched s{}; int load[32] = {};
+    for (int i = 0; i < 32; ++i) { s.n[i] = 0; for (int k = 0; k < 8; ++k) s.it[i][k] = 0; }
+    for (int step = 0; step < 136; ++step) {
+        int code, cost;
+        if (step < 112) { code = 127 - step; cost = 2 * code + 2; }
+        else if (step < 120) { code = 128 + (step - 112); cost = 33; }
+        else { code = 15 - (step - 120); cost = 2 * code + 2; }
+        int best = 0;
+        for (int i = 1; i < 32; ++i) if (load[i] < load[best]) best = i;
+        s.it[best][s.n[best]] = (unsigned char)code; s.n[best] = (unsigned char)(s.n[best] + 1); load[best] += cost;
+    }
+    return s;
+}
+__device__ const DSched g_dsched = make_dsched();
 
 #define CAS __attribute__((address_space(4)))
 #define KARGS() const CAS unsigned char* kp_ = (const CAS unsigned char*)__builtin_amdgcn_kernarg_segment_ptr(); asm volatile("" : "+s"(kp_))
@@ -671,10 +734,10 @@
         if (IN(pb)) {
             PHASE_PTRS();
             bf16_t* WIN = (bf16_t*)(ws + WS_WIN); float* COS = (float*)(ws + WS_COS);
-            pg8::Gemm g{H, WIN + (size_t)l * NIN * D, MTOT, NIN, D}; pg8::StaticOrder S; S.init(MTOT, NIN, G, bx);
+            pg8::Gemm g{H, WIN + (size_t)l * NIN * D}; int bxl = bx; asm volatile("" : "+s"(bxl)); pg8::StaticOrder<MTOT, NIN> S; S.init(G, bxl);
             EpiIn E{QKVG, out, COS, l};
 #ifndef NO_GIN
-            pg8::gemm_phase<EpiIn>(lds, g, S, E);
+            pg8::gemm_phase<EpiIn, MTOT, NIN, D>(lds, g, S, E);
 #endif
             GRID_BAR();
         }
@@ -687,38 +750,31 @@
                 const float s1 = wave_sum(lf[lane] * lf[128 + lane] + lf[64 + lane] * lf[192 + lane]);
                 const float s2 = wave_sum(lf[256 + lane] * lf[384 + lane] + lf[320 + lane] * lf[448 + lane]);
                 const float lam_init = (l == 0) ? 0.2f : 0.47071301834358406f;
-                const float lam = __expf(s1) - __expf(s2) + lam_init;
+                const float lam = __int_as_float(__builtin_amdgcn_readfirstlane(__float_as_int(__expf(s1) - __expf(s2) + lam_init)));
                 const float* subw = KIN(8) + (size_t)(l >> 1) * 256;
-                for (int id = bx; id < 576; id += G) {
-                    if (id < 512) {
-                        const int bh = id & 7, pi = id >> 3, b = bh >> 2, h = bh & 3;
-                        for (int pass = 0; pass < 2; ++pass) {
-                            const int x = pass == 0 ? 127 - pi : pi;
-                            const size_t row0 = (size_t)b * SEQ + (size_t)x * 128;
-                            att::DItem it;
-                            it.q = QKVG + row0 * NIN + h * 256;
-                            it.kv.k0 = (const char*)(QKVG + (size_t)b * SEQ * NIN + 1024 + h * 256); it.kv.k1 = it.kv.k0; it.kv.vd0 = 2048u; it.kv.vd1 = 2048u;
-                            it.kv.stride0 = NIN * 2; it.kv.stride1 = NIN * 2; it.kv.nsplit = 1 << 30;
-                            it.nt_lo = 2 * x + 1; it.nt_hi = 2 * x + 2;
-                            it.o = H + row0 * D + h * 256;
+                const bool tab = (G == 256);
+                const int nitems = tab ? (int)g_dsched.n[bx >> 3] : (1088 - bx + G - 1) / G;
+                for (int k = 0; k < nitems; ++k) {
+                    int bh, code;
+                    if (tab) { bh = bx & 7; code = g_dsched.it[bx >> 3][k]; }
+                    else { const int id = bx + k * G; if (id < 1024) { bh = id & 7; code = id >> 3; } else { bh = (id - 1024) >> 3; code = 128 + ((id - 1024) & 7); } }
+                    const bool pr = code < 128;
+                    const int x = code, s = bh * 8 + (code - 128);
+                    const int b = bh >> 2, h = pr ? (bh & 3) : (s & 3), sb = s >> 2;
+                    const size_t row0 = pr ? (size_t)b * SEQ + (size_t)x * 128 : (size_t)MP + (size_t)sb * DSEQ;
+                    const size_t krow = pr ? (size_t)b * SEQ : row0;
+                    const bf16_t* knew = QKVG + krow * NIN + 1024 + h * 256;
+                    const size_t coff = ((size_t)(l * DBATCH + sb) * PAST) * D + h * 256;
+                    att::DItem it;
+                    it.q = QKVG + row0 * NIN + h * 256;
+                    it.kv.k1 = (const char*)knew; it.kv.vd1 = 2048u; it.kv.stride1 = NIN * 2;
+                    it.kv.k0 = pr ? (const char*)knew : (const char*)(CK + coff); it.kv.vd0 = pr ? 2048u : (unsigned)(WS_CV - WS_CK);
+                    it.kv.stride0 = pr ? NIN * 2 : D * 2; it.kv.nsplit = pr ? (1 << 30) : PAST / 64;
+                    it.nt_lo = pr ? 2 * x + 1 : PAST / 64 + 1; it.nt_hi = pr ? 2 * x + 2 : 0;
+                    it.o = H + row0 * D + h * 256;
 #ifndef NO_DIFF
-                            att::diff_item(it, lds, lam, 1.0f - lam_init, subw);
+                    att::diff_item(it, lds, lam, 1.0f - lam_init, subw);
 #endif
-                        }
-                    } else {
-                        const int s = id - 512, sb = s >> 2, h = s & 3;
-                        const size_t row0 = (size_t)MP + (size_t)sb * DSEQ;
-                        att::DItem it;
-                        it.q = QKVG + row0 * NIN + h * 256;
-                        it.kv.k0 = (const char*)(CK + ((size_t)(l * DBATCH + sb) * PAST) * D + h * 256); it.kv.vd0 = (unsigned)(WS_CV - WS_CK);
-                        it.kv.stride0 = D * 2; it.kv.nsplit = PAST / 64;
-                        it.kv.k1 = (const char*)(QKVG + row0 * NIN + 1024 + h * 256); it.kv.vd1 = 2048u; it.kv.stride1 = NIN * 2;
-                        it.nt_lo = PAST / 64 + 1; it.nt_hi = 0;
-                        it.o = H + row0 * D + h * 256;
-#ifndef NO_DIFF
-                        att::diff_item(it, lds, lam, 1.0f - lam_init, subw);
-#endif
-                    }
                 }
             } else {
                 for (int id = bx; id < 1088; id += G) {
@@ -746,10 +802,10 @@
         if (IN(pb + 2)) {
             PHASE_PTRS();
             bf16_t* WOUT = (bf16_t*)(ws + WS_WOUT);
-            pg8::Gemm g{H, WOUT + (size_t)l * D * D, MTOT, D, D}; pg8::StaticOrder S; S.init(MTOT, D, G, bx);
+            pg8::Gemm g{H, WOUT + (size_t)l * D * D}; int bxl = bx; asm volatile("" : "+s"(bxl)); pg8::StaticOrder<MTOT, D> S; S.init(G, bxl);
             EpiOut E{l == 0 ? KIN(0) : Y, l == 0 ? KIN(1) - (size_t)MP * D : Y, Y};
 #ifndef NO_GOUT
-            pg8::gemm_phase<EpiOut>(lds, g, S, E);
+            pg8::gemm_phase<EpiOut, MTOT, D, D>(lds, g, S, E);
 #endif
             GRID_BAR();
         }
```

Result: faster. 7.014 ms (-3.2%).
